# Kernel tuning notes

Hardware: AMD Instinct MI355X
Metric: run time of the kernel (lower is better)

The kernel has to match this reference:

```python
"""Hybrid diffusion / flow-matching backbone: one inference step of DEPTH layers,
serving a context pass (group i) and a denoising step (group ii) with shared weights.

Per layer (pre-norm; adaLN shift/scale/gate from SiLU(cond) @ w_mod + b_mod):
  h = RMSNorm(x) * (1 + scale1) + shift1
  [q | k | v | u | p] = h @ w_in              (one combined input projection)
  head group B: 2-D neighbourhood attention on (q, k, v), N_HEADS heads, learned 2-D relative bias
  head group A: bidirectional S5 complex-diagonal state space on u (32 groups x 16 ch, 64 states), then GLU
  head group C: multi-scale centred average pooling on p (windows 2/4/8/16) minus identity, per-group linear, per-channel scale
  x = x + gate1 * (concat(B, A, C) @ w_out)
  x = x + gate2 * SwiGLU(RMSNorm(x) * (1 + scale2) + shift2)
Final RMSNorm.
Context tokens use cond = c_ctx and read only context tokens; latent tokens use cond = c,
attend in one softmax to their grid neighbourhood plus all cached context keys, and start
each directional scan from the cached final context state of that direction.

Inputs:
  x_prompt  (BATCH, SEQ, D_MODEL)
  x_sample  (DEC_BATCH, DEC_SEQ, D_MODEL)   grid rows = DEC_SEQ // GRID_W
  c         (DEC_BATCH, D_MODEL)
  cache_k   (DEC_BATCH, DEPTH, N_HEADS, PAST_LEN, HEAD_DIM)
  cache_v   (DEC_BATCH, DEPTH, N_HEADS, PAST_LEN, HEAD_DIM)
  state_ssm (DEC_BATCH, DEPTH, 2, SSM_GROUPS, SSM_STATE, 2)   axes: direction (fwd, bwd), ..., (re, im)
  followed by the weights.
Returns (y_prompt, y_sample, new_cache_k, new_cache_v, new_state_ssm):
  y_prompt      (BATCH, SEQ, D_MODEL)
  y_sample      (DEC_BATCH, DEC_SEQ, D_MODEL)
  new_cache_k   (BATCH, DEPTH, N_HEADS, SEQ, HEAD_DIM)
  new_cache_v   (BATCH, DEPTH, N_HEADS, SEQ, HEAD_DIM)
  new_state_ssm (BATCH, DEPTH, 2, SSM_GROUPS, SSM_STATE, 2)
"""
import math, functools
import jax, jax.numpy as jnp
from jax import lax

D_MODEL = 2048
BATCH = 32
SEQ = 256
DEPTH = 2
DEC_BATCH = 2
DEC_SEQ = 2048
PAST_LEN = 512

GRID_W = 64
N_HEADS = D_MODEL // 128
HEAD_DIM = 64
ATTN_W = N_HEADS * HEAD_DIM
SSM_W = D_MODEL // 4
SSM_GROUP = 16
SSM_GROUPS = SSM_W // SSM_GROUP
SSM_STATE = 64
POOL_W = D_MODEL // 4
POOL_WINDOWS = (2, 4, 8, 16)
POOL_GROUP = POOL_W // len(POOL_WINDOWS)
IN_W = 3 * ATTN_W + SSM_W + POOL_W
SPLITS = (ATTN_W, 2 * ATTN_W, 3 * ATTN_W, 3 * ATTN_W + SSM_W)
WIN_ROWS_MAX = 8
WIN_COLS = 16
Q_BLOCK = 128
FFN_HIDDEN = ((8 * D_MODEL + 3 * 256 - 1) // (3 * 256)) * 256
RMS_EPS = 1e-6
NEG_INF = -1e30


def rms_norm(x, g):
    xf = x.astype(jnp.float32)
    y = xf * lax.rsqrt(jnp.mean(xf * xf, axis=-1, keepdims=True) + RMS_EPS)
    return (y * g.astype(jnp.float32)).astype(x.dtype)


def modulation(cond, w_mod, b_mod):
    m = jax.nn.silu(cond) @ w_mod + b_mod
    return [t[:, None, :] for t in jnp.split(m, 6, axis=-1)]


def to_heads(t):
    b, n, _ = t.shape
    return t.reshape(b, n, N_HEADS, HEAD_DIM).transpose(0, 2, 1, 3)


def from_heads(t):
    b, h, n, d = t.shape
    return t.transpose(0, 2, 1, 3).reshape(b, n, h * d)


def context_attention(q, k, v):
    b, h, n, d = q.shape
    qb = q.reshape(b, h, n // Q_BLOCK, Q_BLOCK, d).transpose(2, 0, 1, 3, 4)

    def block(qi):
        s = jnp.einsum('bhqd,bhkd->bhqk', qi, k).astype(jnp.float32) * HEAD_DIM ** -0.5
        p = jax.nn.softmax(s, axis=-1).astype(v.dtype)
        return jnp.einsum('bhqk,bhkd->bhqd', p, v)

    o = lax.map(block, qb)
    return o.transpose(1, 2, 0, 3, 4).reshape(b, h, n, d)


def latent_attention(q, k, v, ctx_k, ctx_v, rpb):
    f32 = jnp.float32
    b, h, n, d = q.shape
    rows = n // GRID_W
    wr = min(WIN_ROWS_MAX, rows)
    scale = HEAD_DIM ** -0.5
    qg = q.reshape(b, h, rows, GRID_W, d).transpose(2, 0, 1, 3, 4)
    kg = k.reshape(b, h, rows, GRID_W, d)
    vg = v.reshape(b, h, rows, GRID_W, d)
    cols = jnp.arange(GRID_W)
    col_start = jnp.clip(cols - WIN_COLS // 2, 0, GRID_W - WIN_COLS)
    col_mask = (cols[None, :] >= col_start[:, None]) & (cols[None, :] < col_start[:, None] + WIN_COLS)
    dc_idx = jnp.clip(cols[None, :] - cols[:, None], 1 - WIN_COLS, WIN_COLS - 1) + WIN_COLS - 1

    def row(args):
        r, qr = args
        rs = jnp.clip(r - wr // 2, 0, rows - wr)
        kb = lax.dynamic_slice_in_dim(kg, rs, wr, axis=2)
        vb = lax.dynamic_slice_in_dim(vg, rs, wr, axis=2)
        dr_idx = rs + jnp.arange(wr) - r + WIN_ROWS_MAX - 1
        bias = rpb[:, dr_idx[None, :, None], dc_idx[:, None, :]].astype(f32)
        s_loc = jnp.einsum('bhqd,bhrkd->bhqrk', qr, kb).astype(f32) * scale + bias
        s_loc = jnp.where(col_mask[:, None, :], s_loc, NEG_INF).reshape(b, h, GRID_W, wr * GRID_W)
        s_ctx = jnp.einsum('bhqd,bhld->bhql', qr, ctx_k).astype(f32) * scale
        p = jax.nn.softmax(jnp.concatenate([s_loc, s_ctx], axis=-1), axis=-1).astype(v.dtype)
        p_loc = p[..., :wr * GRID_W].reshape(b, h, GRID_W, wr, GRID_W)
        return (jnp.einsum('bhqrk,bhrkd->bhqd', p_loc, vb)
                + jnp.einsum('bhql,bhld->bhqd', p[..., wr * GRID_W:], ctx_v))

    o = lax.map(row, (jnp.arange(rows), qg))
    return o.transpose(1, 2, 0, 3, 4).reshape(b, h, n, d)


def _scan_combine(e1, e2):
    a1, b1 = e1
    a2, b2 = e2
    return a1 * a2, a2 * b1 + b2


def diag_scan(a_bar, bu, h0, reverse):
    a = jnp.broadcast_to(a_bar, bu.shape)
    a_cum, h = lax.associative_scan(_scan_combine, (a, bu), reverse=reverse, axis=1)
    return h + a_cum * h0[:, None]


def ssm_mixer(u, h0, a_re, a_im, log_dt, b_re, b_im, c_re, c_im, d_skip, w_glu, b_glu):
    f32 = jnp.float32
    bsz, n, _ = u.shape
    lam = lax.complex(a_re.astype(f32), a_im.astype(f32))
    dt = jnp.exp(log_dt.astype(f32))[..., None]
    a_bar = jnp.exp(lam * dt)
    b_bar = ((a_bar - 1.0) / lam)[..., None] * lax.complex(b_re.astype(f32), b_im.astype(f32))
    c_mat = lax.complex(c_re.astype(f32), c_im.astype(f32))
    uf = u.astype(f32)
    ug = uf.reshape(bsz, n, SSM_GROUPS, SSM_GROUP)
    y = d_skip.astype(f32) * uf
    finals = []
    for direction, rev in ((0, False), (1, True)):
        bu = jnp.einsum('btgm,gpm->btgp', ug, b_bar[direction])
        h = diag_scan(a_bar[direction], bu, h0[:, direction], rev)
        y = y + jnp.real(jnp.einsum('btgp,gmp->btgm', h, c_mat[direction])).reshape(bsz, n, SSM_W)
        finals.append(h[:, 0] if rev else h[:, -1])
    z = jax.nn.gelu(y).astype(u.dtype) @ w_glu + b_glu
    z_val, z_gate = jnp.split(z, 2, axis=-1)
    return z_val * jax.nn.sigmoid(z_gate), jnp.stack(finals, axis=1)


def pool_mixer(p, w_pool, pool_scale):
    f32 = jnp.float32
    bsz, n, _ = p.shape
    ng = len(POOL_WINDOWS)
    pf = p.astype(f32).reshape(bsz, n, ng, POOL_GROUP)
    csum = jnp.concatenate([jnp.zeros((bsz, 1, ng, POOL_GROUP), f32), jnp.cumsum(pf, axis=1)], axis=1)
    t = jnp.arange(n)[:, None]
    win = jnp.array(POOL_WINDOWS, dtype=jnp.int32)[None, :]
    lo = jnp.clip(t - win // 2, 0, n)
    hi = jnp.clip(t - win // 2 + win, 0, n)
    g_idx = jnp.arange(ng)[None, :]
    sums = csum[:, hi, g_idx] - csum[:, lo, g_idx]
    mixed = sums / (hi - lo).astype(f32)[None, :, :, None] - pf
    out = jnp.einsum('btgc,gcd->btgd', mixed, w_pool.astype(f32)).reshape(bsz, n, POOL_W)
    return (out * pool_scale.astype(f32)).astype(p.dtype)


def swiglu(h, w_in, w_out):
    g, u = jnp.split(h @ w_in, 2, axis=-1)
    return (jax.nn.silu(g) * u) @ w_out


def trunk_layer(x, cond, lp, attend, h0):
    sh1, sc1, g1, sh2, sc2, g2 = modulation(cond, lp['w_mod'], lp['b_mod'])
    h = rms_norm(x, lp['norm1_g']) * (1 + sc1) + sh1
    q, k, v, u, p = jnp.split(h @ lp['w_in'], SPLITS, axis=-1)
    q, k, v = to_heads(q), to_heads(k), to_heads(v)
    a_out = from_heads(attend(q, k, v))
    s_out, s_final = ssm_mixer(u, h0, lp['ssm_a_re'], lp['ssm_a_im'], lp['ssm_log_dt'],
                               lp['ssm_b_re'], lp['ssm_b_im'], lp['ssm_c_re'], lp['ssm_c_im'],
                               lp['ssm_d'], lp['ssm_w_glu'], lp['ssm_b_glu'])
    p_out = pool_mixer(p, lp['pool_w'], lp['pool_scale'])
    mixed = jnp.concatenate([a_out, s_out, p_out], axis=-1) @ lp['w_out']
    x = x + g1 * mixed
    h2 = rms_norm(x, lp['norm2_g']) * (1 + sc2) + sh2
    x = x + g2 * swiglu(h2, lp['ffn_w_in'], lp['ffn_w_out'])
    return x, k, v, s_final


def setup_inputs(seed: int = 0) -> dict:
    key = jax.random.key(seed)
    ks = jax.random.split(key, 32)
    f32 = jnp.float32
    L, D, G, P, M = DEPTH, D_MODEL, SSM_GROUPS, SSM_STATE, SSM_GROUP

    def nrm(k, shape, scale):
        return jax.random.normal(k, shape, f32) * scale

    n_idx = jnp.arange(P, dtype=f32)
    return {
        'x_prompt': nrm(ks[0], (BATCH, SEQ, D), 1.0),
        'x_sample': nrm(ks[1], (DEC_BATCH, DEC_SEQ, D), 1.0),
        'c': nrm(ks[2], (DEC_BATCH, D), 1.0),
        'cache_k': nrm(ks[3], (DEC_BATCH, L, N_HEADS, PAST_LEN, HEAD_DIM), 1.0),
        'cache_v': nrm(ks[4], (DEC_BATCH, L, N_HEADS, PAST_LEN, HEAD_DIM), 1.0),
        'state_ssm': nrm(ks[5], (DEC_BATCH, L, 2, G, P, 2), 0.5),
        'c_ctx': nrm(ks[6], (D,), 1.0),
        'w_mod': nrm(ks[7], (L, D, 6 * D), 0.5 * D ** -0.5),
        'b_mod': nrm(ks[8], (L, 6 * D), 0.01),
        'norm1_g': 1.0 + nrm(ks[9], (L, D), 0.1),
        'norm2_g': 1.0 + nrm(ks[10], (L, D), 0.1),
        'w_in': nrm(ks[11], (L, D, IN_W), D ** -0.5),
        'attn_rpb': nrm(ks[12], (L, N_HEADS, 2 * WIN_ROWS_MAX - 1, 2 * WIN_COLS - 1), 0.1),
        'ssm_a_re': -0.5 + nrm(ks[13], (L, 2, G, P), 0.01),
        'ssm_a_im': math.pi * n_idx + nrm(ks[14], (L, 2, G, P), 0.01),
        'ssm_log_dt': jax.random.uniform(ks[15], (L, 2, G), f32, math.log(1e-3), math.log(1e-1)),
        'ssm_b_re': nrm(ks[16], (L, 2, G, P, M), (2 * M) ** -0.5),
        'ssm_b_im': nrm(ks[17], (L, 2, G, P, M), (2 * M) ** -0.5),
        'ssm_c_re': nrm(ks[18], (L, 2, G, M, P), (2 * P) ** -0.5),
        'ssm_c_im': nrm(ks[19], (L, 2, G, M, P), (2 * P) ** -0.5),
        'ssm_d': nrm(ks[20], (L, SSM_W), 1.0),
        'ssm_w_glu': nrm(ks[21], (L, SSM_W, 2 * SSM_W), SSM_W ** -0.5),
        'ssm_b_glu': nrm(ks[22], (L, 2 * SSM_W), 0.01),
        'pool_w': nrm(ks[23], (L, len(POOL_WINDOWS), POOL_GROUP, POOL_GROUP), POOL_GROUP ** -0.5),
        'pool_scale': 1.0 + nrm(ks[24], (L, POOL_W), 0.1),
        'w_out': nrm(ks[25], (L, D, D), D ** -0.5),
        'ffn_w_in': nrm(ks[26], (L, D, 2 * FFN_HIDDEN), D ** -0.5),
        'ffn_w_out': nrm(ks[27], (L, FFN_HIDDEN, D), FFN_HIDDEN ** -0.5),
        'final_norm_g': 1.0 + nrm(ks[28], (D,), 0.1),
    }


def reference(x_prompt, x_sample, c, cache_k, cache_v, state_ssm, c_ctx, w_mod, b_mod,
              norm1_g, norm2_g, w_in, attn_rpb, ssm_a_re, ssm_a_im, ssm_log_dt,
              ssm_b_re, ssm_b_im, ssm_c_re, ssm_c_im, ssm_d, ssm_w_glu, ssm_b_glu,
              pool_w, pool_scale, w_out, ffn_w_in, ffn_w_out, final_norm_g):
    f32 = jnp.float32

    def layer_params(l):
        return {
            'w_mod': w_mod[l], 'b_mod': b_mod[l], 'norm1_g': norm1_g[l], 'norm2_g': norm2_g[l],
            'w_in': w_in[l], 'ssm_a_re': ssm_a_re[l], 'ssm_a_im': ssm_a_im[l],
            'ssm_log_dt': ssm_log_dt[l], 'ssm_b_re': ssm_b_re[l], 'ssm_b_im': ssm_b_im[l],
            'ssm_c_re': ssm_c_re[l], 'ssm_c_im': ssm_c_im[l], 'ssm_d': ssm_d[l],
            'ssm_w_glu': ssm_w_glu[l], 'ssm_b_glu': ssm_b_glu[l], 'pool_w': pool_w[l],
            'pool_scale': pool_scale[l], 'w_out': w_out[l], 'ffn_w_in': ffn_w_in[l],
            'ffn_w_out': ffn_w_out[l],
        }

    xp = x_prompt
    cond_ctx = c_ctx[None, :]
    h0_ctx = jnp.zeros((x_prompt.shape[0], 2, SSM_GROUPS, SSM_STATE), jnp.complex64)
    ks_out, vs_out, st_out = [], [], []
    for l in range(DEPTH):
        xp, k_l, v_l, fin = trunk_layer(xp, cond_ctx, layer_params(l), context_attention, h0_ctx)
        ks_out.append(k_l)
        vs_out.append(v_l)
        st_out.append(jnp.stack([jnp.real(fin), jnp.imag(fin)], axis=-1))
    y_prompt = rms_norm(xp, final_norm_g)
    new_cache_k = jnp.stack(ks_out, axis=1)
    new_cache_v = jnp.stack(vs_out, axis=1)
    new_state_ssm = jnp.stack(st_out, axis=1)

    xs = x_sample
    for l in range(DEPTH):
        st = state_ssm[:, l]
        h0 = lax.complex(st[..., 0].astype(f32), st[..., 1].astype(f32))
        attend = functools.partial(latent_attention, ctx_k=cache_k[:, l], ctx_v=cache_v[:, l], rpb=attn_rpb[l])
        xs, _, _, _ = trunk_layer(xs, c, layer_params(l), attend, h0)
    y_sample = rms_norm(xs, final_norm_g)

    return (y_prompt, y_sample, new_cache_k, new_cache_v, new_state_ssm)
```

## Files before the change

kernel.hip:

```cpp
#include <hip/hip_runtime.h>
#include <cstdio>
#include <cstdint>

#ifndef PHMASK
#define PHMASK 0xFFFF
#endif
#define PHON(k) (((PHMASK) >> (k)) & 1)
#ifndef MK_N_LAUNCHES
#define MK_N_LAUNCHES 1
#endif

namespace pg8 {
#define PG8_LAS __attribute__((address_space(3)))
typedef unsigned short bf16_t;
typedef short bf16x8 __attribute__((ext_vector_type(8)));
typedef float f32x4 __attribute__((ext_vector_type(4)));
typedef unsigned u32x4 __attribute__((ext_vector_type(4)));
constexpr int BM = 256, BK = 64, HALF = 128, HTB = HALF * BK * 2, STAGE_BYTES = 8 * HTB, NXCD = 8, WGM = 8;

__host__ __device__ __forceinline__ int lds_byte(int r, int c) { const int st = (r >> 4) * 2 + (c >> 5), rr = r & 15, cc = c & 31, ob = rr * 64 + cc * 2; return st * 1024 + (ob ^ (((ob >> 9) & 1) << 5)); }
__host__ __device__ __forceinline__ void stage_rc(int b, int& R, int& C) { const int st = b / 1024, sb = b % 1024, swz = sb ^ (((sb >> 9) & 1) << 5); R = (st >> 1) * 16 + swz / 64; C = (st & 1) * 32 + (swz % 64) / 2; }

struct Unit { int pm, pn; };
struct Gemm { const bf16_t* A; const bf16_t* Bt; int M, N, K; };

struct StaticOrder {
    int nM, nN, nwg, G, c;
    __host__ __device__ void init(int M, int N, int G_, int c_) { nM = M / BM; nN = N / BM; nwg = nM * nN; G = G_; c = c_; }
    __host__ __device__ bool next(int i, Unit& u) const {
        const long L = (long)i * G + c; if (L >= nwg) return false;
        int wgid = (int)L; { const int q = nwg / NXCD, r = nwg % NXCD, xcd = wgid % NXCD, off = wgid / NXCD; wgid = (xcd < r ? xcd * (q + 1) : r * (q + 1) + (xcd - r) * q) + off; }
        const int nig = WGM * nN, gid = wgid / nig, fm = gid * WGM, gsz = (nM - fm) < WGM ? (nM - fm) : WGM;
        u.pm = fm + ((wgid % nig) % gsz); u.pn = (wgid % nig) / gsz; return true;
    }
    __device__ __forceinline__ void a_ready(const Unit&) const {}
    __device__ __forceinline__ void done(const Unit&) const {}
};

__device__ __forceinline__ unsigned cvt_pk_bf16(float lo, float hi) { unsigned r; asm volatile("v_cvt_pk_bf16_f32 %0, %1, %2" : "=v"(r) : "v"(lo), "v"(hi)); return r; }

template <class Epi, class Sched, bool ALIGN_EPI = false, bool SP2 = false>
__device__ __forceinline__ void gemm_phase(PG8_LAS unsigned char* lds, const Gemm g, const Sched& S, const Epi& E, const int tid) {
    const int wid = __builtin_amdgcn_readfirstlane(tid >> 6), lane = tid & 63, wr = wid >> 2, wc = wid & 3, fr = lane & 15, fq = lane >> 4;
    const int K = g.K, nt = K / BK;
    unsigned voffA[2], voffB[2];
#pragma unroll
    for (int i = 0; i < 2; ++i) { int R, C; stage_rc(tid * 16 + i * 8192, R, C);
        voffA[i] = (unsigned)(R * K + C) * 2u; voffB[i] = (unsigned)(R * K + C) * 2u; }
    const size_t kstep = (size_t)(BK * 2);
    const size_t hstep = (size_t)HALF * K * 2;
    const size_t tstep = 2 * hstep;
    const unsigned ldsw = (unsigned)wid * 1024u;
    const int aoff = lds_byte(wr * 64 + fr, fq * 8), boff = lds_byte(wc * 32 + fr, fq * 8);
#define PG8_SA(b, h) (((b) * 2 + (h)) * HTB)
#define PG8_SB(b, h) ((4 + (b) * 2 + (h)) * HTB)
#define PG8_STAGE(bufoff, gbase, voff) do { _Pragma("unroll") for (int _i = 0; _i < 2; ++_i) \
        __builtin_amdgcn_global_load_lds((const unsigned*)((const char*)(gbase) + (voff)[_i]), (PG8_LAS unsigned*)(lds + (bufoff) + ldsw + _i * 8192), 16, 0, 0); } while (0)
#define PG8_LDA(dst, b, h) do { _Pragma("unroll") for (int m = 0; m < 4; ++m) _Pragma("unroll") for (int k = 0; k < 2; ++k) dst[m][k] = *(const PG8_LAS bf16x8*)(lds + PG8_SA(b, h) + aoff + m * 2048 + k * 1024); } while (0)
#define PG8_LDB(dst, b, h) do { _Pragma("unroll") for (int n = 0; n < 2; ++n) _Pragma("unroll") for (int k = 0; k < 2; ++k) dst[n][k] = *(const PG8_LAS bf16x8*)(lds + PG8_SB(b, h) + boff + n * 2048 + k * 1024); } while (0)
#define PG8_MMA(ai, bj, At, Bt) do { __builtin_amdgcn_s_setprio(1); _Pragma("unroll") for (int m = 0; m < 4; ++m) _Pragma("unroll") for (int n = 0; n < 2; ++n) _Pragma("unroll") for (int k = 0; k < 2; ++k) \
        acc[ai][bj][m][n] = __builtin_amdgcn_mfma_f32_16x16x32_bf16(Bt[n][k], At[m][k], acc[ai][bj][m][n], 0, 0, 0); __builtin_amdgcn_s_setprio(0); } while (0)
#define PG8_WAIT_V(n) asm volatile("s_waitcnt vmcnt(" #n ")" ::: "memory")
#define PG8_WAIT_L(n) asm volatile("s_waitcnt lgkmcnt(" #n ")" ::: "memory")
#define PG8_BAR __builtin_amdgcn_s_barrier()
#define PG8_SCHED __builtin_amdgcn_sched_barrier(0)
    Unit cur, nxt; int ui = 0;
    if (!S.next(0, cur)) return;
    f32x4 acc[2][2][4][2];
#pragma unroll
    for (int a = 0; a < 2; ++a)
#pragma unroll
        for (int b = 0; b < 2; ++b)
#pragma unroll
            for (int m = 0; m < 4; ++m)
#pragma unroll
                for (int n = 0; n < 2; ++n) acc[a][b][m][n] = (f32x4){0.f, 0.f, 0.f, 0.f};
    bf16x8 At[4][2], B0[2][2], B1[2][2];
    const char* cA = (const char*)g.A + (size_t)cur.pm * tstep; const char* cB = (const char*)g.Bt + (size_t)cur.pn * tstep;
    S.a_ready(cur);
    if constexpr (SP2) {
        PG8_STAGE(PG8_SB(0, 0), cB, voffB); PG8_STAGE(PG8_SB(0, 1), cB + hstep, voffB); PG8_STAGE(PG8_SA(0, 0), cA, voffA); PG8_STAGE(PG8_SA(0, 1), cA + hstep, voffA);
        if (wr == 1) PG8_BAR;
        PG8_WAIT_V(2); PG8_BAR;
        PG8_STAGE(PG8_SB(1, 0), cB + kstep, voffB); PG8_STAGE(PG8_SA(1, 0), cA + kstep, voffA); PG8_STAGE(PG8_SB(1, 1), cB + hstep + kstep, voffB);
        PG8_WAIT_V(6); PG8_BAR;
    } else {
        PG8_STAGE(PG8_SB(0, 0), cB, voffB); PG8_STAGE(PG8_SA(0, 0), cA, voffA); PG8_STAGE(PG8_SB(0, 1), cB + hstep, voffB); PG8_STAGE(PG8_SA(0, 1), cA + hstep, voffA);
        if (wr == 1) PG8_BAR;
        PG8_WAIT_V(4); PG8_BAR;
        PG8_STAGE(PG8_SB(1, 0), cB + kstep, voffB); PG8_STAGE(PG8_SA(1, 0), cA + kstep, voffA); PG8_STAGE(PG8_SB(1, 1), cB + hstep + kstep, voffB);
        PG8_WAIT_V(6); PG8_BAR;
    }
    for (;;) {
        const bool has_next = S.next(ui + 1, nxt);
        const char* nA = has_next ? (const char*)g.A + (size_t)nxt.pm * tstep : cA; const char* nB = has_next ? (const char*)g.Bt + (size_t)nxt.pn * tstep : cB;
        for (int t = 0; t < nt; t += 2) {
            const bool last = (t == nt - 2);
            const char* a1 = cA + (size_t)(t + 1) * kstep;
            const char* a2 = last ? nA : cA + (size_t)(t + 2) * kstep; const char* b2 = last ? nB : cB + (size_t)(t + 2) * kstep;
            const char* a3 = a2 + kstep; const char* b3 = b2 + kstep;
            if (last && has_next) S.a_ready(nxt);
            if constexpr (SP2) {
            PG8_LDB(B0, 0, 0); PG8_LDB(B1, 0, 1); PG8_SCHED; PG8_LDA(At, 0, 0); PG8_STAGE(PG8_SA(1, 1), a1 + hstep, voffA);
            PG8_WAIT_V(8); PG8_WAIT_L(0); PG8_BAR; PG8_MMA(0, 0, At, B0); PG8_MMA(0, 1, At, B1); PG8_BAR; PG8_SCHED;
            PG8_LDA(At, 0, 1); PG8_STAGE(PG8_SB(0, 0), b2, voffB); PG8_STAGE(PG8_SB(0, 1), b2 + hstep, voffB); PG8_STAGE(PG8_SA(0, 0), a2, voffA);
            PG8_WAIT_V(8); PG8_WAIT_L(0); PG8_BAR; PG8_MMA(1, 0, At, B0); PG8_MMA(1, 1, At, B1); PG8_BAR; PG8_SCHED;
            PG8_LDB(B0, 1, 0); PG8_LDB(B1, 1, 1); PG8_SCHED; PG8_LDA(At, 1, 0); PG8_STAGE(PG8_SA(0, 1), a2 + hstep, voffA);
            PG8_WAIT_V(8); PG8_WAIT_L(0); PG8_BAR; PG8_MMA(0, 0, At, B0); PG8_MMA(0, 1, At, B1); PG8_BAR; PG8_SCHED;
            PG8_LDA(At, 1, 1); PG8_STAGE(PG8_SB(1, 0), b3, voffB); PG8_STAGE(PG8_SB(1, 1), b3 + hstep, voffB); PG8_STAGE(PG8_SA(1, 0), a3, voffA);
            PG8_WAIT_V(8); PG8_WAIT_L(0); PG8_BAR; PG8_MMA(1, 0, At, B0); PG8_MMA(1, 1, At, B1); PG8_BAR; PG8_SCHED;
            } else {
            PG8_LDB(B0, 0, 0); PG8_SCHED; PG8_LDA(At, 0, 0); PG8_STAGE(PG8_SA(1, 1), a1 + hstep, voffA);
            PG8_WAIT_L(8); PG8_BAR; PG8_WAIT_L(0); PG8_MMA(0, 0, At, B0); PG8_BAR; PG8_SCHED;
            PG8_LDB(B1, 0, 1); PG8_STAGE(PG8_SB(0, 0), b2, voffB);
            PG8_BAR; PG8_WAIT_L(0); PG8_MMA(0, 1, At, B1); PG8_BAR;
            PG8_LDA(At, 0, 1); PG8_STAGE(PG8_SA(0, 0), a2, voffA);
            PG8_BAR; PG8_WAIT_L(0); PG8_MMA(1, 0, At, B0); PG8_BAR; PG8_SCHED;
            PG8_STAGE(PG8_SB(0, 1), b2 + hstep, voffB);
            PG8_WAIT_V(6); PG8_BAR; PG8_MMA(1, 1, At, B1); PG8_BAR;
            PG8_LDB(B0, 1, 0); PG8_SCHED; PG8_LDA(At, 1, 0); PG8_STAGE(PG8_SA(0, 1), a2 + hstep, voffA);
            PG8_WAIT_L(8); PG8_BAR; PG8_WAIT_L(0); PG8_MMA(0, 0, At, B0); PG8_BAR; PG8_SCHED;
            PG8_LDB(B1, 1, 1); PG8_STAGE(PG8_SB(1, 0), b3, voffB);
            PG8_BAR; PG8_WAIT_L(0); PG8_MMA(0, 1, At, B1); PG8_BAR;
            PG8_LDA(At, 1, 1); PG8_STAGE(PG8_SA(1, 0), a3, voffA);
            PG8_BAR; PG8_WAIT_L(0); PG8_MMA(1, 0, At, B0); PG8_BAR; PG8_SCHED;
            PG8_STAGE(PG8_SB(1, 1), b3 + hstep, voffB);
            PG8_WAIT_V(6); PG8_BAR; PG8_MMA(1, 1, At, B1); PG8_BAR;
            }
        }
        if constexpr (ALIGN_EPI) { if (wr == 0) PG8_BAR; }
        E(acc, cur, wr, wc, fr, fq); S.done(cur);
        if (!has_next) break;
#pragma unroll
        for (int a = 0; a < 2; ++a)
#pragma unroll
            for (int b = 0; b < 2; ++b)
#pragma unroll
                for (int m = 0; m < 4; ++m)
#pragma unroll
                    for (int n = 0; n < 2; ++n) acc[a][b][m][n] = (f32x4){0.f, 0.f, 0.f, 0.f};
        cur = nxt; cA = nA; cB = nB; ++ui;
        if constexpr (ALIGN_EPI) { if (wr == 1) PG8_BAR; }
    }
    PG8_WAIT_V(0);
    if constexpr (!ALIGN_EPI) { if (wr == 0) PG8_BAR; }
    PG8_BAR;
#undef PG8_SA
#undef PG8_SB
#undef PG8_STAGE
#undef PG8_LDA
#undef PG8_LDB
#undef PG8_MMA
#undef PG8_WAIT_V
#undef PG8_WAIT_L
#undef PG8_BAR
#undef PG8_SCHED
}
}

constexpr int D = 2048, NCTX = 8192, NLAT = 4096, MTOK = NCTX + NLAT;
constexpr int DEPTH = 2, NH = 16, HD = 64, ATTW = 1024, SSMW = 512, POOLW = 512, INW = 4096, FFH = 5632;
constexpr int SEQ = 256, DSEQ = 2048, PAST = 512, GW = 64;
constexpr float RMS_EPS = 1e-6f;
constexpr float LOG2E = 1.4426950408889634f;
constexpr float QSCALE = 0.125f * LOG2E;

constexpr size_t OUT_YP = 0, OUT_YS = (size_t)NCTX * D, OUT_CK = OUT_YS + (size_t)NLAT * D, OUT_CV = OUT_CK + (size_t)32 * 2 * 16 * 256 * 64, OUT_ST = OUT_CV + (size_t)32 * 2 * 16 * 256 * 64;

constexpr size_t MiB = 1u << 20;
constexpr size_t WS_CTL = 0, CTL_ZERO_BYTES = 1 * MiB;
constexpr size_t WS_MODP = 1 * MiB;
constexpr size_t WS_MODF = 6 * MiB;
constexpr size_t WS_KC = 8 * MiB;
constexpr size_t WS_CVT = 12 * MiB;
constexpr size_t WS_WIN = 16 * MiB;
constexpr size_t WS_WOUT = 48 * MiB;
constexpr size_t WS_WFI = 64 * MiB;
constexpr size_t WS_WFO = 152 * MiB;
constexpr size_t WS_WGLU = 196 * MiB;
constexpr size_t WS_H = 200 * MiB;
constexpr size_t WS_QH = 248 * MiB, WS_KH = 272 * MiB, WS_VT = 296 * MiB;
constexpr size_t WS_UB = 320 * MiB, WS_PB = 344 * MiB, WS_YF = 368 * MiB, WS_YB = 392 * MiB;
constexpr size_t WS_YA = 416 * MiB;
constexpr size_t WS_CAT = 428 * MiB;
constexpr size_t WS_XA = 476 * MiB;
constexpr size_t WS_HID = 572 * MiB;
constexpr size_t WS_END = 704 * MiB;
constexpr int CW_BAR = 4096;

constexpr int RING_BYTES = 131072;
constexpr int LDSCTL_OFF = 139264, MISC_OFF = LDSCTL_OFF + 320;
constexpr int LDS_BYTES = 147456;

#define GAS __attribute__((address_space(1)))
#define LAS __attribute__((address_space(3)))
typedef unsigned short bf16;
typedef unsigned v4u __attribute__((ext_vector_type(4)));
typedef unsigned v2u __attribute__((ext_vector_type(2)));
typedef float f32x4 __attribute__((ext_vector_type(4)));
typedef float f32x2 __attribute__((ext_vector_type(2)));
typedef short bf16x8 __attribute__((ext_vector_type(8)));
#define LDS_WAIT() asm volatile("s_waitcnt lgkmcnt(0)" ::: "memory")
#define VM_WAIT() asm volatile("s_waitcnt vmcnt(0)" ::: "memory")
__device__ __forceinline__ unsigned f2bf(float f) { unsigned u = __builtin_bit_cast(unsigned, f); return (u + 0x7fffu + ((u >> 16) & 1u)) >> 16; }
__device__ __forceinline__ unsigned pk2(float lo, float hi) { return pg8::cvt_pk_bf16(lo, hi); }

#define XB_TMO      128
#define XB_XCNT(j)  (256  + 64 * (j))
#define XB_XSUB(j)  (1280 + 64 * (j))
#define XB_XGEN(j)  (2304 + 64 * (j))
#define XB_TOP      3328
#define XB_TOPGEN   3392
#define XCD_BAR_WORDS 3456
#define XB_SPIN_CAP (1u << 18)
__device__ __forceinline__ unsigned xb_ld(unsigned* p)              { return __hip_atomic_load(p, __ATOMIC_RELAXED, __HIP_MEMORY_SCOPE_AGENT); }
__device__ __forceinline__ unsigned xb_add(unsigned* p, unsigned v) { return __hip_atomic_fetch_add(p, v, __ATOMIC_RELAXED, __HIP_MEMORY_SCOPE_AGENT); }
__device__ __forceinline__ unsigned xb_xcc_id() { return (unsigned)__builtin_amdgcn_s_getreg((3 << 11) | 20) & 0xFu; }
#define XB_SPIN(cond, bar) do { unsigned _sp = 0; while (cond) { __builtin_amdgcn_s_sleep(1); \
    if ((++_sp & 255u) == 0u) { if (xb_ld(&(bar)[XB_TMO])) break; if (_sp > XB_SPIN_CAP) { atomicAdd(&(bar)[XB_TMO], 1u); break; } } } } while (0)
struct XcdBarrier { unsigned* bar; unsigned x; volatile LAS unsigned* st; };
__device__ __forceinline__ XcdBarrier xcd_barrier_post(unsigned* bar, volatile LAS unsigned* st) {
    XcdBarrier b; b.bar = bar; b.x = xb_xcc_id(); b.st = st;
    if (threadIdx.x == 0) (void)xb_add(&bar[XB_XCNT(b.x)], 1u);
    return b;
}
__device__ __forceinline__ void xcd_barrier_complete(unsigned* bar, unsigned x, unsigned& nloc, unsigned& nx) {
    const unsigned G = gridDim.x * gridDim.y * gridDim.z;
    unsigned sum, cnt, mine, sp = 0u;
    for (;;) {
        sum = 0u; cnt = 0u; mine = 0u;
#pragma unroll
        for (unsigned j = 0; j < 16; ++j) { const unsigned c = xb_ld(&bar[XB_XCNT(j)]); sum += c; cnt += (c > 0u) ? 1u : 0u; mine = (j == x) ? c : mine; }
        if (sum == G) break;
        __builtin_amdgcn_s_sleep(1);
        if ((++sp & 255u) == 0u) { if (xb_ld(&bar[XB_TMO])) break; if (sp > XB_SPIN_CAP) { atomicAdd(&bar[XB_TMO], 1u); break; } }
    }
    nloc = mine > 0u ? mine : 1u; nx = cnt > 0u ? cnt : 1u;
}
__device__ __forceinline__ void xcd_barrier(const XcdBarrier& b) {
    asm volatile("s_waitcnt vmcnt(0)" ::: "memory");
    __syncthreads();
    if (threadIdx.x == 0) {
        unsigned* bar = b.bar;
        __builtin_amdgcn_s_waitcnt(0);
        unsigned nloc = b.st[0], nx = b.st[1];
        if (nloc == 0u) { xcd_barrier_complete(bar, b.x, nloc, nx); b.st[0] = nloc; b.st[1] = nx; }
        const unsigned old = xb_add(&bar[XB_XSUB(b.x)], 1u);
        const unsigned gen = old / nloc;
        if (old + 1u == (gen + 1u) * nloc) {
            __builtin_amdgcn_fence(__ATOMIC_RELEASE, "agent");
            asm volatile("s_waitcnt vmcnt(0)" ::: "memory");
            const unsigned og = xb_add(&bar[XB_TOP], 1u);
            const unsigned tg = og / nx;
            if (og + 1u == (tg + 1u) * nx) xb_add(&bar[XB_TOPGEN], 1u);
            else XB_SPIN(xb_ld(&bar[XB_TOPGEN]) == tg, bar);
            __builtin_amdgcn_fence(__ATOMIC_ACQUIRE, "agent");
            xb_add(&bar[XB_XGEN(b.x)], 1u);
            asm volatile("s_waitcnt vmcnt(0)" ::: "memory");
        } else {
            XB_SPIN(xb_ld(&bar[XB_XGEN(b.x)]) == gen, bar);
            __builtin_amdgcn_fence(__ATOMIC_ACQUIRE, "agent");
            asm volatile("s_waitcnt vmcnt(0)" ::: "memory");
        }
    }
    __syncthreads();
}

struct Args { const float* in[29]; float* out; unsigned char* ws; int ph_lo, ph_hi; };
enum { I_XP = 0, I_XS, I_C, I_CK, I_CV, I_ST, I_CCTX, I_WMOD, I_BMOD, I_N1G, I_N2G, I_WIN, I_RPB, I_ARE, I_AIM, I_LDT, I_BRE, I_BIM, I_CRE, I_CIM, I_SD, I_WGLU, I_BGLU,
       I_POOLW, I_POOLS, I_WOUT, I_WFI, I_WFO, I_FNG };

__device__ __forceinline__ float wave_sum(float v) {
#pragma unroll
    for (int o = 1; o < 64; o <<= 1) v += __shfl_xor(v, o);
    return v;
}
__device__ __forceinline__ int invperm32(int s) { return 16 * ((s >> 2) & 1) + 4 * (s >> 3) + (s & 3); }
__device__ __forceinline__ int bt_row(int s, int kind, int HS) {
    int d = s;
    if (kind == 1) { const int half = s >= HS ? 1 : 0; const int j = s - half * HS; d = (j >> 7) * 256 + half * 128 + (j & 127); }
    return (d & ~31) + invperm32(d & 31);
}
__device__ __forceinline__ size_t hrow(int row, int h) {
    if (row < NCTX) return ((size_t)((row >> 8) * 16 + h) << 8) + (size_t)(row & 255);
    const int r = row - NCTX; return (size_t)NCTX * 16 + ((size_t)((r >> 11) * 16 + h) << 11) + (size_t)(r & 2047);
}
__device__ __forceinline__ size_t vtidx(int row, int h, int d) {
    if (row < NCTX) return (((size_t)((row >> 8) * 16 + h) * 64 + d) << 8) + (size_t)(row & 255);
    const int r = row - NCTX; return (size_t)NCTX * 1024 + (((size_t)((r >> 11) * 16 + h) * 64 + d) << 11) + (size_t)(r & 2047);
}
__device__ __forceinline__ int cond_of_row(int row) { return row < NCTX ? 0 : 1 + ((row - NCTX) >> 11); }

__device__ __forceinline__ void transpose_item(const float* W, int ldw, int K, bf16* WT, int kind, int HS, LAS float* scr, int kb, int nb, int lane) {
    const int k0 = 64 * kb, n0 = 64 * nb;
    f32x4 v[16];
#pragma unroll
    for (int i = 0; i < 16; ++i) { const int kk = 4 * i + (lane >> 4); v[i] = *(const f32x4*)(W + (size_t)(k0 + kk) * ldw + n0 + 4 * (lane & 15)); }
#pragma unroll
    for (int i = 0; i < 16; ++i) { const int kk = 4 * i + (lane >> 4); LAS float* s = scr + kk * 65 + 4 * (lane & 15); s[0] = v[i][0]; s[1] = v[i][1]; s[2] = v[i][2]; s[3] = v[i][3]; }
    LDS_WAIT(); asm volatile("" ::: "memory");
    const int c = lane & 7;
#pragma unroll
    for (int j = 0; j < 8; ++j) { const int n = (lane >> 3) + 8 * j; const LAS float* s = scr + (8 * c) * 65 + n;
        v4u o; o.x = pk2(s[0 * 65], s[1 * 65]); o.y = pk2(s[2 * 65], s[3 * 65]); o.z = pk2(s[4 * 65], s[5 * 65]); o.w = pk2(s[6 * 65], s[7 * 65]);
        const int dr = bt_row(n0 + n, kind, HS);
        *(v4u*)(WT + (size_t)dr * K + k0 + 8 * c) = o; }
    LDS_WAIT(); asm volatile("" ::: "memory");
}
__device__ __forceinline__ void fold_item(const float* win_l, const float* pw_l, const float* ps_l, bf16* WT, int g, int kb, int lane) {
    const int k0 = 8 * kb;
    float a0[8], a1[8];
#pragma unroll
    for (int k = 0; k < 8; ++k) { a0[k] = 0.f; a1[k] = 0.f; }
    const float* wg = pw_l + (size_t)g * 128 * 128;
    for (int c = 0; c < 128; ++c) {
        const float b0 = wg[c * 128 + lane], b1 = wg[c * 128 + 64 + lane];
#pragma unroll
        for (int k = 0; k < 8; ++k) { const float a = win_l[(size_t)(k0 + k) * INW + 3584 + 128 * g + c]; a0[k] += a * b0; a1[k] += a * b1; }
    }
    const float s0 = ps_l[128 * g + lane], s1 = ps_l[128 * g + 64 + lane];
    v4u o0, o1;
    o0.x = pk2(a0[0] * s0, a0[1] * s0); o0.y = pk2(a0[2] * s0, a0[3] * s0); o0.z = pk2(a0[4] * s0, a0[5] * s0); o0.w = pk2(a0[6] * s0, a0[7] * s0);
    o1.x = pk2(a1[0] * s1, a1[1] * s1); o1.y = pk2(a1[2] * s1, a1[3] * s1); o1.z = pk2(a1[4] * s1, a1[5] * s1); o1.w = pk2(a1[6] * s1, a1[7] * s1);
    *(v4u*)(WT + (size_t)bt_row(3584 + 128 * g + lane, 0, 0) * D + k0) = o0;
    *(v4u*)(WT + (size_t)bt_row(3584 + 128 * g + 64 + lane, 0, 0) * D + k0) = o1;
}
__device__ __forceinline__ void modp_item(const float* wmod, const float* cvec, const float* cctx, float* modp, int l, int kc, int wcol, int lane) {
    const int col4 = wcol * 64 + lane;
    f32x4 a0 = {0.f, 0.f, 0.f, 0.f}, a1 = a0, a2 = a0;
    const float* wp = wmod + ((size_t)l * D + (size_t)kc * 128) * (6 * D) + 4 * col4;
#pragma unroll 8
    for (int k = 0; k < 128; ++k) {
        const int kk = kc * 128 + k;
        const f32x4 w = *(const f32x4*)(wp + (size_t)k * (6 * D));
        const float c0 = cctx[kk], c1 = cvec[kk], c2 = cvec[D + kk];
        const float s0 = c0 / (1.f + __expf(-c0)), s1 = c1 / (1.f + __expf(-c1)), s2 = c2 / (1.f + __expf(-c2));
        a0 += w * s0; a1 += w * s1; a2 += w * s2;
    }
    float* o = modp + ((size_t)(l * 16 + kc) * 3) * (6 * D) + 4 * col4;
    *(f32x4*)(o) = a0; *(f32x4*)(o + 6 * D) = a1; *(f32x4*)(o + 12 * D) = a2;
}

__device__ __forceinline__ void norm_row(const float* xrow, const float* gain, const float* shv, const float* scv, bf16* obf, float* of32, int lane) {
    f32x4 v[8]; float s = 0.f;
#pragma unroll
    for (int j = 0; j < 8; ++j) { v[j] = *(const f32x4*)(xrow + 4 * (64 * j + lane)); s += (v[j][0] * v[j][0] + v[j][1] * v[j][1]) + (v[j][2] * v[j][2] + v[j][3] * v[j][3]); }
    const float rstd = 1.0f / sqrtf(wave_sum(s) * (1.f / D) + RMS_EPS);
#pragma unroll
    for (int j = 0; j < 8; ++j) {
        const int c = 4 * (64 * j + lane);
        const f32x4 g = *(const f32x4*)(gain + c);
        f32x4 y = v[j] * rstd * g;
        if (obf) {
            const f32x4 sc = *(const f32x4*)(scv + c), sh = *(const f32x4*)(shv + c);
            y = y * (sc + 1.0f) + sh;
            v2u o; o.x = pk2(y[0], y[1]); o.y = pk2(y[2], y[3]);
            *(v2u*)(obf + c) = o;
        } else {
            *(f32x4*)(of32 + c) = y;
        }
    }
}

using pg8::Unit;
struct EpiIn {
    bf16 *qh, *kh, *vt; float *ub, *pb, *outk, *outv; int layer;
    static constexpr bool PERM = false, AFTER_DRAIN = false;
    __device__ __forceinline__ void operator()(const f32x4 (&acc)[2][2][4][2], const Unit& u, int wr, int wc, int fr, int fq) const {
        const int pn = u.pn, seg = pn >> 2;
#pragma unroll
        for (int ai = 0; ai < 2; ++ai)
#pragma unroll
            for (int m = 0; m < 4; ++m) {
                const int row = u.pm * 256 + ai * 128 + wr * 64 + m * 16 + fr;
#pragma unroll
                for (int bj = 0; bj < 2; ++bj) {
                    const f32x4 v0 = acc[ai][bj][m][0], v1 = acc[ai][bj][m][1];
                    const int cl = (pn & 3) * 256 + bj * 128 + wc * 32 + 8 * fq;
                    if (seg == 0) {
                        const int h = cl >> 6, d = cl & 63;
                        v4u w; w.x = pk2(v0[0] * QSCALE, v0[1] * QSCALE); w.y = pk2(v0[2] * QSCALE, v0[3] * QSCALE); w.z = pk2(v1[0] * QSCALE, v1[1] * QSCALE); w.w = pk2(v1[2] * QSCALE, v1[3] * QSCALE);
                        *(v4u*)(qh + hrow(row, h) * 64 + d) = w;
                    } else if (seg == 1) {
                        const int h = cl >> 6, d = cl & 63;
                        v4u w; w.x = pk2(v0[0], v0[1]); w.y = pk2(v0[2], v0[3]); w.z = pk2(v1[0], v1[1]); w.w = pk2(v1[2], v1[3]);
                        *(v4u*)(kh + hrow(row, h) * 64 + d) = w;
                        if (row < NCTX) { float* o = outk + ((((size_t)(row >> 8) * 2 + layer) * 16 + h) * 256 + (row & 255)) * 64 + d; *(f32x4*)o = v0; *(f32x4*)(o + 4) = v1; }
                    } else if (seg == 2) {
                        const int h = cl >> 6, d = cl & 63;
                        const size_t b0 = vtidx(row, h, d); const size_t st = row < NCTX ? 256 : 2048;
                        vt[b0] = (bf16)f2bf(v0[0]); vt[b0 + st] = (bf16)f2bf(v0[1]); vt[b0 + 2 * st] = (bf16)f2bf(v0[2]); vt[b0 + 3 * st] = (bf16)f2bf(v0[3]);
                        vt[b0 + 4 * st] = (bf16)f2bf(v1[0]); vt[b0 + 5 * st] = (bf16)f2bf(v1[1]); vt[b0 + 6 * st] = (bf16)f2bf(v1[2]); vt[b0 + 7 * st] = (bf16)f2bf(v1[3]);
                        if (row < NCTX) { float* o = outv + ((((size_t)(row >> 8) * 2 + layer) * 16 + h) * 256 + (row & 255)) * 64 + d; *(f32x4*)o = v0; *(f32x4*)(o + 4) = v1; }
                    } else {
                        float* o = (cl < 512 ? ub + (size_t)row * 512 + cl : pb + (size_t)row * 512 + (cl - 512));
                        *(f32x4*)o = v0; *(f32x4*)(o + 4) = v1;
                    }
                }
            }
    }
};
struct EpiGlu {
    bf16* cat; const float* bias;
    static constexpr bool PERM = false, AFTER_DRAIN = false;
    __device__ __forceinline__ void operator()(const f32x4 (&acc)[2][2][4][2], const Unit& u, int wr, int wc, int fr, int fq) const {
        const int j0 = u.pn * 128 + wc * 32 + 8 * fq;
        const f32x4 bv0 = *(const f32x4*)(bias + j0), bv1 = *(const f32x4*)(bias + j0 + 4), bg0 = *(const f32x4*)(bias + 512 + j0), bg1 = *(const f32x4*)(bias + 512 + j0 + 4);
#pragma unroll
        for (int ai = 0; ai < 2; ++ai)
#pragma unroll
            for (int m = 0; m < 4; ++m) {
                const int row = u.pm * 256 + ai * 128 + wr * 64 + m * 16 + fr;
                const f32x4 a0 = acc[ai][0][m][0] + bv0, a1 = acc[ai][0][m][1] + bv1, g0 = acc[ai][1][m][0] + bg0, g1 = acc[ai][1][m][1] + bg1;
                float r[8];
#pragma unroll
                for (int i = 0; i < 4; ++i) { r[i] = a0[i] / (1.f + __expf(-g0[i])); r[4 + i] = a1[i] / (1.f + __expf(-g1[i])); }
                v4u w; w.x = pk2(r[0], r[1]); w.y = pk2(r[2], r[3]); w.z = pk2(r[4], r[5]); w.w = pk2(r[6], r[7]);
                *(v4u*)(cat + (size_t)row * D + 1024 + j0) = w;
            }
    }
};
struct EpiRes {
    const float* xin_ctx; const float* xin_lat; float* xo; const float* gate;
    static constexpr bool PERM = false, AFTER_DRAIN = false;
    __device__ __forceinline__ void operator()(const f32x4 (&acc)[2][2][4][2], const Unit& u, int wr, int wc, int fr, int fq) const {
        const int row0 = u.pm * 256;
        const float* gp = gate + (size_t)cond_of_row(row0) * (6 * D);
        const float* xi = row0 < NCTX ? xin_ctx + (size_t)row0 * D : xin_lat + (size_t)(row0 - NCTX) * D;
        float* xout = xo + (size_t)row0 * D;
#pragma unroll
        for (int bj = 0; bj < 2; ++bj) {
            const int col = u.pn * 256 + bj * 128 + wc * 32 + 8 * fq;
            const f32x4 g0 = *(const f32x4*)(gp + col), g1 = *(const f32x4*)(gp + col + 4);
#pragma unroll
            for (int ai = 0; ai < 2; ++ai)
#pragma unroll
                for (int m = 0; m < 4; ++m) {
                    const size_t off = (size_t)(ai * 128 + wr * 64 + m * 16 + fr) * D + col;
                    const f32x4 x0 = *(const f32x4*)(xi + off), x1 = *(const f32x4*)(xi + off + 4);
                    *(f32x4*)(xout + off) = x0 + g0 * acc[ai][bj][m][0];
                    *(f32x4*)(xout + off + 4) = x1 + g1 * acc[ai][bj][m][1];
                }
        }
    }
};
struct EpiSwi {
    bf16* hid;
    static constexpr bool PERM = false, AFTER_DRAIN = false;
    __device__ __forceinline__ void operator()(const f32x4 (&acc)[2][2][4][2], const Unit& u, int wr, int wc, int fr, int fq) const {
        const int j0 = u.pn * 128 + wc * 32 + 8 * fq;
#pragma unroll
        for (int ai = 0; ai < 2; ++ai)
#pragma unroll
            for (int m = 0; m < 4; ++m) {
                const int row = u.pm * 256 + ai * 128 + wr * 64 + m * 16 + fr;
                const f32x4 g0 = acc[ai][0][m][0], g1 = acc[ai][0][m][1], u0 = acc[ai][1][m][0], u1 = acc[ai][1][m][1];
                float r[8];
#pragma unroll
                for (int i = 0; i < 4; ++i) { r[i] = g0[i] / (1.f + __expf(-g0[i])) * u0[i]; r[4 + i] = g1[i] / (1.f + __expf(-g1[i])) * u1[i]; }
                v4u w; w.x = pk2(r[0], r[1]); w.y = pk2(r[2], r[3]); w.z = pk2(r[4], r[5]); w.w = pk2(r[6], r[7]);
                *(v4u*)(hid + (size_t)row * FFH + j0) = w;
            }
    }
};

#define MFMA16(a, b, c) __builtin_amdgcn_mfma_f32_16x16x32_bf16((a), (b), (c), 0, 0, 0)
template <bool LOCAL, class KP, class VP, class BIAS>
__device__ __forceinline__ void attn_chunk(const bf16x8 (&qf)[2], const KP& kp, const VP& vp, const BIAS& biasf, float& m_run, float& l_run, f32x4 (&o)[4]) {
    f32x4 s[8][2];
#pragma unroll
    for (int p = 0; p < 8; ++p)
#pragma unroll
        for (int blk = 0; blk < 2; ++blk) {
            const bf16* kr = kp(p, blk);
            const bf16x8 a0 = *(const bf16x8*)(kr), a1 = *(const bf16x8*)(kr + 32);
            f32x4 z = {0.f, 0.f, 0.f, 0.f};
            z = MFMA16(a0, qf[0], z); z = MFMA16(a1, qf[1], z);
            s[p][blk] = z;
        }
    if (LOCAL) {
#pragma unroll
        for (int p = 0; p < 8; ++p)
#pragma unroll
            for (int blk = 0; blk < 2; ++blk)
#pragma unroll
                for (int r = 0; r < 4; ++r) s[p][blk][r] = biasf(p, blk, r, s[p][blk][r]);
    }
    float mx = s[0][0][0];
#pragma unroll
    for (int p = 0; p < 8; ++p)
#pragma unroll
        for (int blk = 0; blk < 2; ++blk)
#pragma unroll
            for (int r = 0; r < 4; ++r) mx = fmaxf(mx, s[p][blk][r]);
    mx = fmaxf(mx, __shfl_xor(mx, 16)); mx = fmaxf(mx, __shfl_xor(mx, 32));
    const float m_new = fmaxf(m_run, mx);
    const float alpha = __builtin_amdgcn_exp2f(m_run - m_new);
    l_run *= alpha;
#pragma unroll
    for (int db = 0; db < 4; ++db) o[db] = o[db] * alpha;
    m_run = m_new;
    float ls = 0.f;
    bf16x8 pb[8];
#pragma unroll
    for (int p = 0; p < 8; ++p) {
        float e[8];
#pragma unroll
        for (int blk = 0; blk < 2; ++blk)
#pragma unroll
            for (int r = 0; r < 4; ++r) { e[blk * 4 + r] = __builtin_amdgcn_exp2f(s[p][blk][r] - m_new); ls += e[blk * 4 + r]; }
        v4u w; w.x = pk2(e[0], e[1]); w.y = pk2(e[2], e[3]); w.z = pk2(e[4], e[5]); w.w = pk2(e[6], e[7]);
        pb[p] = __builtin_bit_cast(bf16x8, w);
    }
    l_run += ls;
#pragma unroll
    for (int p = 0; p < 8; ++p)
#pragma unroll
        for (int db = 0; db < 4; ++db) {
            const bf16x8 vf = *(const bf16x8*)(vp(p, db));
            o[db] = MFMA16(vf, pb[p], o[db]);
        }
}
__device__ __forceinline__ void attn_store(bf16* cat, int qrow, int h, int g, float l_run, const f32x4 (&o)[4]) {
    float l = l_run; l += __shfl_xor(l, 16); l += __shfl_xor(l, 32);
    const float inv = 1.0f / l;
    bf16* op = cat + (size_t)qrow * D + h * 64 + 4 * g;
#pragma unroll
    for (int db = 0; db < 4; ++db) { v2u w; w.x = pk2(o[db][0] * inv, o[db][1] * inv); w.y = pk2(o[db][2] * inv, o[db][3] * inv); *(v2u*)(op + 16 * db) = w; }
}
__device__ __forceinline__ void attn_ctx_wave(const bf16* qh, const bf16* kh, const bf16* vt, bf16* cat, int b, int h, int qb, int lane) {
    const int i = lane & 15, g = lane >> 4;
    const size_t hb = ((size_t)(b * 16 + h)) << 8;
    const bf16* qp = qh + (hb + qb * 16 + i) * 64 + 8 * g;
    bf16x8 qf[2]; qf[0] = *(const bf16x8*)qp; qf[1] = *(const bf16x8*)(qp + 32);
    const bf16* kbase = kh + (hb + 8 * (i >> 2) + (i & 3)) * 64 + 8 * g;
    const bf16* vbase = vt + (((size_t)(b * 16 + h) * 64 + i) << 8) + 8 * g;
    float m_run = -INFINITY, l_run = 0.f; f32x4 o[4];
#pragma unroll
    for (int db = 0; db < 4; ++db) o[db] = (f32x4){0.f, 0.f, 0.f, 0.f};
    auto kp = [&](int p, int blk) { return kbase + (32 * p + 4 * blk) * 64; };
    auto vp = [&](int p, int db) { return vbase + (size_t)(16 * db) * 256 + 32 * p; };
    auto nb = [&](int, int, int, float v) { return v; };
    attn_chunk<false>(qf, kp, vp, nb, m_run, l_run, o);
    attn_store(cat, b * 256 + qb * 16 + i, h, g, l_run, o);
}
__device__ __forceinline__ void attn_lat_wave(const bf16* qh, const bf16* kh, const bf16* vt, const bf16* kc, const bf16* cvt, const float* rpb_lh, bf16* cat,
                                              int layer, int b, int h, int r, int cq, int lane) {
    const int i = lane & 15, g = lane >> 4;
    const int c0 = 16 * cq;
    const int cs0 = (cq == 0) ? 0 : (cq == 1) ? 8 : (cq == 2) ? 24 : 32;
    const int rs = min(max(r - 4, 0), 24);
    const size_t hb = (size_t)NCTX * 16 + (((size_t)(b * 16 + h)) << 11);
    const int tq = r * 64 + c0 + i;
    const bf16* qp = qh + (hb + tq) * 64 + 8 * g;
    bf16x8 qf[2]; qf[0] = *(const bf16x8*)qp; qf[1] = *(const bf16x8*)(qp + 32);
    float m_run = -INFINITY, l_run = 0.f; f32x4 o[4];
#pragma unroll
    for (int db = 0; db < 4; ++db) o[db] = (f32x4){0.f, 0.f, 0.f, 0.f};
    auto nb = [&](int, int, int, float v) { return v; };
    const size_t cb = ((size_t)(b * 2 + layer) * 16 + h);
    const bf16* ckbase = kc + (cb * 512 + 8 * (i >> 2) + (i & 3)) * 64 + 8 * g;
    const bf16* cvbase = cvt + (cb * 64 + i) * 512 + 8 * g;
#pragma unroll 1
    for (int ch = 0; ch < 2; ++ch) {
        auto kp = [&](int p, int blk) { return ckbase + (256 * ch + 32 * p + 4 * blk) * 64; };
        auto vp = [&](int p, int db) { return cvbase + (size_t)(16 * db) * 512 + 256 * ch + 32 * p; };
        attn_chunk<false>(qf, kp, vp, nb, m_run, l_run, o);
    }
    {
        const bf16* kbase = kh + (hb + (size_t)rs * 64 + cs0 + 8 * (i >> 2) + (i & 3)) * 64 + 8 * g;
        const bf16* vbase = vt + (size_t)NCTX * 1024 + (((size_t)(b * 16 + h) * 64 + i) << 11) + (size_t)rs * 64 + cs0 + 8 * g;
        auto kp = [&](int p, int blk) { return kbase + (64 * p + 4 * blk) * 64; };
        auto vp = [&](int p, int db) { return vbase + (size_t)(16 * db) * 2048 + 64 * p; };
        const int c = c0 + i;
        const int cst = min(max(c - 8, 0), 48);
        auto bf = [&](int p, int blk, int rr, float v) {
            const int kcol = cs0 + 8 * g + 4 * blk + rr;
            const int dr = rs + p - r + 7;
            const int dc = min(max(kcol - c, -15), 15) + 15;
            const float bias = rpb_lh[dr * 31 + dc] * LOG2E;
            return (kcol >= cst && kcol < cst + 16) ? v + bias : -1e30f;
        };
        attn_chunk<true>(qf, kp, vp, bf, m_run, l_run, o);
    }
    attn_store(cat, NCTX + b * 2048 + tq, h, g, l_run, o);
}

struct SsmPar { float are, aim; float bbr[16], bbi[16]; bf16x8 cf[4]; };
__device__ __forceinline__ void ssm_params(SsmPar& P, const Args& a, int layer, int dir, int g, int lane) {
    const int ldg = (layer * 2 + dir) * 32 + g;
    const float lre = a.in[I_ARE][(size_t)ldg * 64 + lane], lim = a.in[I_AIM][(size_t)ldg * 64 + lane];
    const float dt = expf(a.in[I_LDT][ldg]);
    const float mag = expf(lre * dt);
    float ang = lim * dt;
    const float kq = rintf(ang * 0.15915494309189535f);
    ang = fmaf(-kq, 6.2831854820251465f, ang); ang = fmaf(-kq, -1.7484555e-07f, ang);
    const float sn = sinf(ang), cs = cosf(ang);
    P.are = mag * cs; P.aim = mag * sn;
    const float xr = P.are - 1.0f, xi = P.aim, den = 1.0f / (lre * lre + lim * lim);
    const float cr = (xr * lre + xi * lim) * den, ci = (xi * lre - xr * lim) * den;
    const float* br = a.in[I_BRE] + ((size_t)ldg * 64 + lane) * 16; const float* bi = a.in[I_BIM] + ((size_t)ldg * 64 + lane) * 16;
#pragma unroll
    for (int q = 0; q < 4; ++q) {
        const f32x4 r4 = *(const f32x4*)(br + 4 * q), i4 = *(const f32x4*)(bi + 4 * q);
#pragma unroll
        for (int e = 0; e < 4; ++e) { P.bbr[4 * q + e] = cr * r4[e] - ci * i4[e]; P.bbi[4 * q + e] = cr * i4[e] + ci * r4[e]; }
    }
    const int m = lane & 15, gq = lane >> 4;
    const float* cre = a.in[I_CRE] + ((size_t)ldg * 16 + m) * 64; const float* cim = a.in[I_CIM] + ((size_t)ldg * 16 + m) * 64;
#pragma unroll
    for (int s = 0; s < 4; ++s) {
        const int p0 = 16 * s + 4 * gq;
        const f32x4 r4 = *(const f32x4*)(cre + p0), i4 = *(const f32x4*)(cim + p0);
        v4u w; w.x = pk2(r4[0], -i4[0]); w.y = pk2(r4[1], -i4[1]); w.z = pk2(r4[2], -i4[2]); w.w = pk2(r4[3], -i4[3]);
        P.cf[s] = __builtin_bit_cast(bf16x8, w);
    }
}
template <bool DO_Y>
__device__ __forceinline__ void ssm_scan256(const SsmPar& P, const float* ub, float* ybuf, int row0, int dir, int g, float& hr, float& hi, LAS float* ulds, LAS unsigned* hb, int lane) {
    const int col = lane & 15, gq = lane >> 4;
#pragma unroll 1
    for (int half = 0; half < 2; ++half) {
        const int tok_lo = dir ? 128 * (1 - half) : 128 * half;
        LDS_WAIT();
#pragma unroll
        for (int q = 0; q < 8; ++q) {
            const int j = 16 * q + (lane >> 2), c4 = lane & 3;
            const f32x4 v = *(const f32x4*)(ub + (size_t)(row0 + tok_lo + j) * 512 + g * 16 + 4 * c4);
            *(LAS f32x4*)(ulds + j * 16 + 4 * c4) = v;
        }
        LDS_WAIT(); asm volatile("" ::: "memory");
#pragma unroll 1
        for (int sb = 0; sb < 8; ++sb) {
#pragma unroll
            for (int i = 0; i < 16; ++i) {
                const int j = dir ? 127 - (16 * sb + i) : 16 * sb + i;
                const LAS f32x4* up = (const LAS f32x4*)(ulds + j * 16);
                const f32x4 u0 = up[0], u1 = up[1], u2 = up[2], u3 = up[3];
                float br0 = P.bbr[0] * u0[0], bi0 = P.bbi[0] * u0[0], br1 = P.bbr[1] * u0[1], bi1 = P.bbi[1] * u0[1];
                br0 = fmaf(P.bbr[2], u0[2], br0); bi0 = fmaf(P.bbi[2], u0[2], bi0); br1 = fmaf(P.bbr[3], u0[3], br1); bi1 = fmaf(P.bbi[3], u0[3], bi1);
                br0 = fmaf(P.bbr[4], u1[0], br0); bi0 = fmaf(P.bbi[4], u1[0], bi0); br1 = fmaf(P.bbr[5], u1[1], br1); bi1 = fmaf(P.bbi[5], u1[1], bi1);
                br0 = fmaf(P.bbr[6], u1[2], br0); bi0 = fmaf(P.bbi[6], u1[2], bi0); br1 = fmaf(P.bbr[7], u1[3], br1); bi1 = fmaf(P.bbi[7], u1[3], bi1);
                br0 = fmaf(P.bbr[8], u2[0], br0); bi0 = fmaf(P.bbi[8], u2[0], bi0); br1 = fmaf(P.bbr[9], u2[1], br1); bi1 = fmaf(P.bbi[9], u2[1], bi1);
                br0 = fmaf(P.bbr[10], u2[2], br0); bi0 = fmaf(P.bbi[10], u2[2], bi0); br1 = fmaf(P.bbr[11], u2[3], br1); bi1 = fmaf(P.bbi[11], u2[3], bi1);
                br0 = fmaf(P.bbr[12], u3[0], br0); bi0 = fmaf(P.bbi[12], u3[0], bi0); br1 = fmaf(P.bbr[13], u3[1], br1); bi1 = fmaf(P.bbi[13], u3[1], bi1);
                br0 = fmaf(P.bbr[14], u3[2], br0); bi0 = fmaf(P.bbi[14], u3[2], bi0); br1 = fmaf(P.bbr[15], u3[3], br1); bi1 = fmaf(P.bbi[15], u3[3], bi1);
                const float nr = fmaf(P.are, hr, fmaf(-P.aim, hi, br0 + br1));
                const float ni = fmaf(P.are, hi, fmaf(P.aim, hr, bi0 + bi1));
                hr = nr; hi = ni;
                if (DO_Y) hb[(j & 15) * 68 + lane] = pk2(hr, hi);
            }
            if (DO_Y) {
                LDS_WAIT(); asm volatile("" ::: "memory");
                f32x4 y = {0.f, 0.f, 0.f, 0.f};
#pragma unroll
                for (int s = 0; s < 4; ++s) {
                    const bf16x8 bfr = *(const LAS bf16x8*)((const LAS unsigned char*)hb + col * 272 + (32 * s + 8 * gq) * 2);
                    y = MFMA16(P.cf[s], bfr, y);
                }
                const int jb = dir ? 127 - (16 * sb + 15) : 16 * sb;
                *(f32x4*)(ybuf + (size_t)(row0 + tok_lo + jb + col) * 512 + g * 16 + 4 * gq) = y;
                LDS_WAIT(); asm volatile("" ::: "memory");
            }
        }
    }
}

constexpr int NPH = 3 + 9 * DEPTH;
__global__ void __launch_bounds__(512, 2) mega_fwd(Args args) {
    extern __shared__ __attribute__((aligned(16))) unsigned char lds_raw[];
    LAS unsigned char* lds = (LAS unsigned char*)lds_raw;
    volatile LAS unsigned* MISC = (volatile LAS unsigned*)(lds + MISC_OFF);
    const int tid0 = threadIdx.x;
    const int G = gridDim.x;
    for (int u = tid0; u < (LDS_BYTES - LDSCTL_OFF) / 4; u += 512) ((LAS unsigned*)(lds + LDSCTL_OFF))[u] = 0u;
    __syncthreads();
    XcdBarrier bar; bar.bar = (unsigned*)(args.ws + WS_CTL) + CW_BAR; bar.x = 0; bar.st = nullptr;
    const bool multi = (args.ph_hi - args.ph_lo) > 1;
    if (multi) bar = xcd_barrier_post((unsigned*)(args.ws + WS_CTL) + CW_BAR, MISC + 8);

#pragma unroll 1
    for (int ph = args.ph_lo; ph < args.ph_hi; ++ph) {
        const int layer = ph < 3 ? 0 : (ph - 3) / 9;
        const int kind = ph < 3 ? ph : 3 + (ph - 3) % 9;
        int tid = threadIdx.x; asm volatile("" : "+v"(tid));
        const int lane = tid & 63, wave = __builtin_amdgcn_readfirstlane(tid >> 6);
        int bx = blockIdx.x; asm volatile("" : "+s"(bx));
        const int vcu = (G % 8 == 0) ? (bx % 8) * (G / 8) + bx / 8 : bx;
        const int gw = vcu * 8 + wave, NGW = G * 8;
        size_t opq = 0; asm volatile("" : "+s"(opq));
        unsigned char* ws = args.ws + opq;
        float* modp = (float*)(ws + WS_MODP); float* modf = (float*)(ws + WS_MODF);
        bf16* kcb = (bf16*)(ws + WS_KC); bf16* cvt = (bf16*)(ws + WS_CVT);
        bf16* Hb = (bf16*)(ws + WS_H); bf16* QH = (bf16*)(ws + WS_QH); bf16* KH = (bf16*)(ws + WS_KH); bf16* VT = (bf16*)(ws + WS_VT);
        float* UB = (float*)(ws + WS_UB); float* PB = (float*)(ws + WS_PB); float* YF = (float*)(ws + WS_YF); float* YB = (float*)(ws + WS_YB);
        bf16* YA = (bf16*)(ws + WS_YA); bf16* CAT = (bf16*)(ws + WS_CAT); float* XA = (float*)(ws + WS_XA); bf16* HID = (bf16*)(ws + WS_HID);
        bf16* WIN = (bf16*)(ws + WS_WIN) + (size_t)layer * INW * D;
        bf16* WOUT = (bf16*)(ws + WS_WOUT) + (size_t)layer * D * D;
        bf16* WFI = (bf16*)(ws + WS_WFI) + (size_t)layer * 2 * FFH * D;
        bf16* WFO = (bf16*)(ws + WS_WFO) + (size_t)layer * D * FFH;
        bf16* WGLU = (bf16*)(ws + WS_WGLU) + (size_t)layer * 1024 * 512;
        const float* modl = modf + (size_t)layer * 3 * (6 * D);

        if (PHON(0) && kind == 0) {
            LAS float* scr = (LAS float*)(lds + wave * 16640);
            constexpr int N_MODP = 2 * 16 * 48;
            constexpr int T_IN = 32 * 56, T_OUT = 32 * 32, T_FI = 32 * 176, T_FO = 88 * 32, T_GLU = 8 * 16, T_L = T_IN + T_OUT + T_FI + T_FO + T_GLU;
            constexpr int N_FOLD = 2 * 4 * 256, N_CACHE = 4096;
            constexpr int NITEMS = N_MODP + 2 * T_L + N_FOLD + 2 * N_CACHE;
            for (int it = gw; it < NITEMS; it += NGW) {
                int r = it;
                if (r < N_MODP) { const int l = r / 768, q = r % 768; modp_item(args.in[I_WMOD], args.in[I_C], args.in[I_CCTX], modp, l, q / 48, q % 48, lane); continue; } r -= N_MODP;
                if (r < 2 * T_L) {
                    const int l = r / T_L; r %= T_L;
                    if (r < T_IN) { transpose_item(args.in[I_WIN] + (size_t)l * D * INW, INW, D, (bf16*)(ws + WS_WIN) + (size_t)l * INW * D, 0, 0, scr, r / 56, r % 56, lane); continue; } r -= T_IN;
                    if (r < T_OUT) { transpose_item(args.in[I_WOUT] + (size_t)l * D * D, D, D, (bf16*)(ws + WS_WOUT) + (size_t)l * D * D, 0, 0, scr, r / 32, r % 32, lane); continue; } r -= T_OUT;
                    if (r < T_FI) { transpose_item(args.in[I_WFI] + (size_t)l * D * 2 * FFH, 2 * FFH, D, (bf16*)(ws + WS_WFI) + (size_t)l * 2 * FFH * D, 1, FFH, scr, r / 176, r % 176, lane); continue; } r -= T_FI;
                    if (r < T_FO) { transpose_item(args.in[I_WFO] + (size_t)l * FFH * D, D, FFH, (bf16*)(ws + WS_WFO) + (size_t)l * D * FFH, 0, 0, scr, r / 32, r % 32, lane); continue; } r -= T_FO;
                    transpose_item(args.in[I_WGLU] + (size_t)l * 512 * 1024, 1024, 512, (bf16*)(ws + WS_WGLU) + (size_t)l * 1024 * 512, 1, 512, scr, r / 16, r % 16, lane); continue;
                }
                r -= 2 * T_L;
                if (r < N_FOLD) { const int l = r / 1024, q = r % 1024; fold_item(args.in[I_WIN] + (size_t)l * D * INW, args.in[I_POOLW] + (size_t)l * 4 * 128 * 128, args.in[I_POOLS] + (size_t)l * 512,
                                                                              (bf16*)(ws + WS_WIN) + (size_t)l * INW * D, q / 256, q % 256, lane); continue; }
                r -= N_FOLD;
                if (r < N_CACHE) {
                    const size_t e = (size_t)r * 512 + lane * 8;
                    const f32x4 a0 = *(const f32x4*)(args.in[I_CK] + e), a1 = *(const f32x4*)(args.in[I_CK] + e + 4);
                    v4u w; w.x = pk2(a0[0], a0[1]); w.y = pk2(a0[2], a0[3]); w.z = pk2(a1[0], a1[1]); w.w = pk2(a1[2], a1[3]);
                    *(v4u*)(kcb + e) = w; continue;
                }
                r -= N_CACHE;
                {
                    const int blh = r >> 6, rem = r & 63, dgrp = rem >> 3, tg = rem & 7;
                    const int t0 = tg * 64 + lane;
                    const float* src = args.in[I_CV] + ((size_t)blh * 512 + t0) * 64 + dgrp * 8;
                    const f32x4 a0 = *(const f32x4*)src, a1 = *(const f32x4*)(src + 4);
                    bf16* dst = cvt + ((size_t)blh * 64 + dgrp * 8) * 512 + t0;
                    dst[0] = (bf16)f2bf(a0[0]); dst[512] = (bf16)f2bf(a0[1]); dst[1024] = (bf16)f2bf(a0[2]); dst[1536] = (bf16)f2bf(a0[3]);
                    dst[2048] = (bf16)f2bf(a1[0]); dst[2560] = (bf16)f2bf(a1[1]); dst[3072] = (bf16)f2bf(a1[2]); dst[3584] = (bf16)f2bf(a1[3]);
                }
            }
        } else if (PHON(1) && kind == 1) {
            for (int e = bx * 512 + tid; e < 2 * 3 * 6 * D; e += G * 512) {
                const int l = e / (3 * 6 * D), rj = e % (3 * 6 * D), rr = rj / (6 * D), j = rj % (6 * D);
                float s = args.in[I_BMOD][(size_t)l * 6 * D + j];
#pragma unroll
                for (int kc = 0; kc < 16; ++kc) s += modp[((size_t)(l * 16 + kc) * 3 + rr) * (6 * D) + j];
                modf[e] = s;
            }
        } else if (PHON(2) && (kind == 2 || kind == 8 || kind == 11)) {
            const bool fin = (kind == 11 && layer == DEPTH - 1);
            const int nl = (kind == 11) ? layer + 1 : layer;
            const int which = (kind == 8) ? 3 : 0;
            for (int row = gw; row < MTOK; row += NGW) {
                const float* xr = (kind == 2) ? (row < NCTX ? args.in[I_XP] + (size_t)row * D : args.in[I_XS] + (size_t)(row - NCTX) * D) : XA + (size_t)row * D;
                if (fin) { norm_row(xr, args.in[I_FNG], nullptr, nullptr, nullptr, args.out + (size_t)row * D, lane); }
                else {
                    const float* mrow = modf + ((size_t)nl * 3 + cond_of_row(row)) * (6 * D);
                    const float* gain = (kind == 8 ? args.in[I_N2G] : args.in[I_N1G]) + (size_t)nl * D;
                    norm_row(xr, gain, mrow + which * D, mrow + (which + 1) * D, Hb + (size_t)row * D, nullptr, lane);
                }
            }
        } else if (PHON(3) && kind == 3) {
            pg8::Gemm g{Hb, WIN, MTOK, INW, D}; pg8::StaticOrder S; S.init(MTOK, INW, G, bx);
            EpiIn E{QH, KH, VT, UB, PB, args.out + OUT_CK, args.out + OUT_CV, layer};
            pg8::gemm_phase<EpiIn, pg8::StaticOrder, true, true>(lds, g, S, E, tid);
        } else if (PHON(4) && kind == 4) {
            constexpr int T_SL = 128, T_AL = 512, T_SC = 256, T_AC = 1024, T_PL = 384, T_ALL = T_SL + T_AL + T_SC + T_AC + T_PL;
            LAS float* ulds = (LAS float*)(lds + wave * 8192);
            LAS unsigned* hbuf = (LAS unsigned*)(lds + 65536 + wave * 4352);
            LAS float* Fl = (LAS float*)(lds + 65536 + 8 * 4352);
            for (int task = bx; task < T_ALL; task += G) {
                int r = task;
                int tl = lane; asm volatile("" : "+v"(tl));
                const int tidl = wave * 64 + tl;
                if (r < T_SL) {
                    const int b = r >> 6, g = (r >> 1) & 31, dir = r & 1, c = wave;
                    SsmPar P; ssm_params(P, args, layer, dir, g, tl);
                    const int row0 = NCTX + b * 2048 + 256 * c;
                    float hr = 0.f, hi = 0.f;
                    ssm_scan256<false>(P, UB, nullptr, row0, dir, g, hr, hi, ulds, hbuf, tl);
                    Fl[(c * 64 + tl) * 2] = hr; Fl[(c * 64 + tl) * 2 + 1] = hi;
                    __syncthreads();
                    float pr = P.are, pi = P.aim;
#pragma unroll
                    for (int q = 0; q < 8; ++q) { const float nr = pr * pr - pi * pi, ni = 2.f * pr * pi; pr = nr; pi = ni; }
                    const float* st = args.in[I_ST] + ((((size_t)(b * 2 + layer) * 2 + dir) * 32 + g) * 64 + tl) * 2;
                    hr = st[0]; hi = st[1];
                    if (dir == 0) { for (int cc = 0; cc < c; ++cc) { const float fr_ = Fl[(cc * 64 + tl) * 2], fi_ = Fl[(cc * 64 + tl) * 2 + 1]; const float nr = pr * hr - pi * hi + fr_, ni = pr * hi + pi * hr + fi_; hr = nr; hi = ni; } }
                    else { for (int cc = 7; cc > c; --cc) { const float fr_ = Fl[(cc * 64 + tl) * 2], fi_ = Fl[(cc * 64 + tl) * 2 + 1]; const float nr = pr * hr - pi * hi + fr_, ni = pr * hi + pi * hr + fi_; hr = nr; hi = ni; } }
                    ssm_scan256<true>(P, UB, dir ? YB : YF, row0, dir, g, hr, hi, ulds, hbuf, tl);
                    __syncthreads();
                    continue;
                }
                r -= T_SL;
                if (r < T_AL) {
                    const int b = r >> 8, h = (r >> 4) & 15, rp = r & 15;
                    attn_lat_wave(QH, KH, VT, kcb, cvt, args.in[I_RPB] + ((size_t)layer * 16 + h) * 15 * 31, CAT, layer, b, h, 2 * rp + (wave >> 2), wave & 3, tl);
                    continue;
                }
                r -= T_AL;
                if (r < T_SC) {
                    const int item = r * 8 + wave; const int b = item >> 6, g = (item >> 1) & 31, dir = item & 1;
                    SsmPar P; ssm_params(P, args, layer, dir, g, tl);
                    float hr = 0.f, hi = 0.f;
                    ssm_scan256<true>(P, UB, dir ? YB : YF, b * 256, dir, g, hr, hi, ulds, hbuf, tl);
                    float* so = args.out + OUT_ST + ((((size_t)(b * 2 + layer) * 2 + dir) * 32 + g) * 64 + tl) * 2;
                    *(f32x2*)so = (f32x2){hr, hi};
                    continue;
                }
                r -= T_SC;
                if (r < T_AC) {
                    const int b = r >> 5, h = (r >> 1) & 15, half = r & 1;
                    attn_ctx_wave(QH, KH, VT, CAT, b, h, half * 8 + wave, tl);
                    continue;
                }
                r -= T_AC;
                {
                    const int row0 = r * 32; const int ch = tidl; const int win = 2 << (ch >> 7);
                    const int seq0 = row0 < NCTX ? (row0 & ~255) : NCTX + ((row0 - NCTX) & ~2047);
                    const int n = row0 < NCTX ? 256 : 2048;
                    for (int i = 0; i < 32; ++i) {
                        const int t = row0 + i - seq0;
                        const int lo = max(t - win / 2, 0), hi2 = min(t - win / 2 + win, n);
                        float s = 0.f;
                        for (int q = lo; q < hi2; ++q) s += PB[(size_t)(seq0 + q) * 512 + ch];
                        const float v = s / (float)(hi2 - lo) - PB[(size_t)(row0 + i) * 512 + ch];
                        CAT[(size_t)(row0 + i) * D + 1536 + ch] = (bf16)f2bf(v);
                    }
                }
            }
        } else if (PHON(5) && kind == 5) {
            const float* dsk = args.in[I_SD] + (size_t)layer * 512;
            for (size_t e4 = (size_t)bx * 512 + tid; e4 < (size_t)MTOK * 128; e4 += (size_t)G * 512) {
                const int c4 = (int)(e4 & 127) * 4;
                const f32x4 u = *(const f32x4*)(UB + e4 * 4), yf = *(const f32x4*)(YF + e4 * 4), yb = *(const f32x4*)(YB + e4 * 4), dd = *(const f32x4*)(dsk + c4);
                float o[4];
#pragma unroll
                for (int i = 0; i < 4; ++i) { const float x = dd[i] * u[i] + yf[i] + yb[i]; const float z = 0.7978845608028654f * (x + 0.044715f * x * x * x); o[i] = x / (1.f + __expf(-2.f * z)); }
                v2u w; w.x = pk2(o[0], o[1]); w.y = pk2(o[2], o[3]);
                *(v2u*)(YA + e4 * 4) = w;
            }
        } else if (PHON(6) && kind == 6) {
            pg8::Gemm g{YA, WGLU, MTOK, 1024, 512}; pg8::StaticOrder S; S.init(MTOK, 1024, G, bx);
            EpiGlu E{CAT, args.in[I_BGLU] + (size_t)layer * 1024};
            pg8::gemm_phase<EpiGlu, pg8::StaticOrder, true, true>(lds, g, S, E, tid);
        } else if (PHON(7) && kind == 7) {
            pg8::Gemm g{CAT, WOUT, MTOK, D, D}; pg8::StaticOrder S; S.init(MTOK, D, G, bx);
            EpiRes E{layer == 0 ? args.in[I_XP] : XA, layer == 0 ? args.in[I_XS] : XA + (size_t)NCTX * D, XA, modl + 2 * D};
            pg8::gemm_phase<EpiRes, pg8::StaticOrder, true, true>(lds, g, S, E, tid);
        } else if (PHON(9) && kind == 9) {
            pg8::Gemm g{Hb, WFI, MTOK, 2 * FFH, D}; pg8::StaticOrder S; S.init(MTOK, 2 * FFH, G, bx);
            EpiSwi E{HID};
            pg8::gemm_phase<EpiSwi, pg8::StaticOrder, true, true>(lds, g, S, E, tid);
        } else if (PHON(10) && kind == 10) {
            pg8::Gemm g{HID, WFO, MTOK, D, FFH}; pg8::StaticOrder S; S.init(MTOK, D, G, bx);
            EpiRes E{XA, XA + (size_t)NCTX * D, XA, modl + 5 * D};
            pg8::gemm_phase<EpiRes, pg8::StaticOrder, true, true>(lds, g, S, E, tid);
        }
        if (ph + 1 < args.ph_hi) xcd_barrier(bar);
    }
}

extern "C" void kernel_launch(void* const* d_in, const int* in_sizes, int n_in, void* d_out, int out_size, void* d_ws, size_t ws_size, hipStream_t stream) {
    static int grid = 0;
    if (grid == 0) {
        if (n_in != 29 || ws_size < WS_END) { fprintf(stderr, "kernel_launch: need 29 inputs and >= %zu bytes of workspace; got %d, %zu\n", (size_t)WS_END, n_in, ws_size); grid = -1; return; }
        int dev = 0, cus = 0;
        if (hipGetDevice(&dev) != hipSuccess || hipDeviceGetAttribute(&cus, hipDeviceAttributeMultiprocessorCount, dev) != hipSuccess) { grid = -1; return; }
        if (hipFuncSetAttribute((const void*)mega_fwd, hipFuncAttributeMaxDynamicSharedMemorySize, LDS_BYTES) != hipSuccess) { fprintf(stderr, "kernel_launch: hipFuncSetAttribute failed\n"); grid = -1; return; }
        (void)hipGetLastError();
        grid = cus;
    }
    if (grid < 0) return;
    (void)hipMemsetAsync((char*)d_ws + WS_CTL, 0, CTL_ZERO_BYTES, stream);
    Args a{};
    for (int i = 0; i < 29; ++i) a.in[i] = (const float*)d_in[i];
    a.out = (float*)d_out; a.ws = (unsigned char*)d_ws;
#if MK_N_LAUNCHES == 1
    a.ph_lo = 0; a.ph_hi = NPH;
    hipLaunchKernelGGL(mega_fwd, dim3(grid), dim3(512), LDS_BYTES, stream, a);
#else
    for (int p = 0; p < NPH; ++p) { a.ph_lo = p; a.ph_hi = p + 1; hipLaunchKernelGGL(mega_fwd, dim3(grid), dim3(512), LDS_BYTES, stream, a); }
#endif
}
```

Baseline: 3.581 ms.

## Stage attention K/V in LDS, MFMA-based SSM input projection, dynamic task queue

Attention tasks now load the context K/V chunks cooperatively into LDS as whole-workgroup tasks and read MFMA fragments from LDS, where each wave previously gathered them from global memory. The SSM scan computes B·u with bf16 MFMA using split hi/lo inputs instead of scalar FMAs. The mixed phase 4 uses an atomic work queue with reordered task types, pooling is specialised per window size, and replay and mask debug macros are added. This adds bf16 rounding in the SSM input path and extra workgroup barriers.

```diff
diff --git a/kernel.hip b/kernel.hip
--- a/kernel.hip
+++ b/kernel.hip
@@ -6,6 +6,15 @@
 #define PHMASK 0xFFFF
 #endif
 #define PHON(k) (((PHMASK) >> (k)) & 1)
+#ifndef REPMASK
+#define REPMASK 0
+#endif
+#ifndef MIXMASK
+#define MIXMASK 31
+#endif
+#ifndef REPLAYER
+#define REPLAYER -1
+#endif
 #ifndef MK_N_LAUNCHES
 #define MK_N_LAUNCHES 1
 #endif
@@ -186,7 +195,7 @@
 constexpr size_t WS_XA = 476 * MiB;
 constexpr size_t WS_HID = 572 * MiB;
 constexpr size_t WS_END = 704 * MiB;
-constexpr int CW_BAR = 4096;
+constexpr int CW_BAR = 4096, CW_TASK = 512;
 
 constexpr int RING_BYTES = 131072;
 constexpr int LDSCTL_OFF = 139264, MISC_OFF = LDSCTL_OFF + 320;
@@ -417,6 +426,7 @@
                 for (int i = 0; i < 4; ++i) { r[i] = a0[i] / (1.f + __expf(-g0[i])); r[4 + i] = a1[i] / (1.f + __expf(-g1[i])); }
                 v4u w; w.x = pk2(r[0], r[1]); w.y = pk2(r[2], r[3]); w.z = pk2(r[4], r[5]); w.w = pk2(r[6], r[7]);
                 *(v4u*)(cat + (size_t)row * D + 1024 + j0) = w;
+                asm volatile("" ::: "memory");
             }
     }
 };
@@ -440,6 +450,7 @@
                     const f32x4 x0 = *(const f32x4*)(xi + off), x1 = *(const f32x4*)(xi + off + 4);
                     *(f32x4*)(xout + off) = x0 + g0 * acc[ai][bj][m][0];
                     *(f32x4*)(xout + off + 4) = x1 + g1 * acc[ai][bj][m][1];
+                    if (m & 1) asm volatile("" ::: "memory");
                 }
         }
     }
@@ -460,22 +471,22 @@
                 for (int i = 0; i < 4; ++i) { r[i] = g0[i] / (1.f + __expf(-g0[i])) * u0[i]; r[4 + i] = g1[i] / (1.f + __expf(-g1[i])) * u1[i]; }
                 v4u w; w.x = pk2(r[0], r[1]); w.y = pk2(r[2], r[3]); w.z = pk2(r[4], r[5]); w.w = pk2(r[6], r[7]);
                 *(v4u*)(hid + (size_t)row * FFH + j0) = w;
+                asm volatile("" ::: "memory");
             }
     }
 };
 
 #define MFMA16(a, b, c) __builtin_amdgcn_mfma_f32_16x16x32_bf16((a), (b), (c), 0, 0, 0)
-template <bool LOCAL, class KP, class VP, class BIAS>
-__device__ __forceinline__ void attn_chunk(const bf16x8 (&qf)[2], const KP& kp, const VP& vp, const BIAS& biasf, float& m_run, float& l_run, f32x4 (&o)[4]) {
+constexpr int AK_PITCH = 144, AV_OFF = 256 * AK_PITCH, AV_PITCH = 528, ACHUNK_BYTES = AV_OFF + 64 * AV_PITCH;
+template <bool LOCAL, class KF, class VF, class BIAS>
+__device__ __forceinline__ void attn_chunk(const bf16x8 (&qf)[2], const KF& kf, const VF& vf, const BIAS& biasf, float& m_run, float& l_run, f32x4 (&o)[4]) {
     f32x4 s[8][2];
 #pragma unroll
     for (int p = 0; p < 8; ++p)
 #pragma unroll
         for (int blk = 0; blk < 2; ++blk) {
-            const bf16* kr = kp(p, blk);
-            const bf16x8 a0 = *(const bf16x8*)(kr), a1 = *(const bf16x8*)(kr + 32);
             f32x4 z = {0.f, 0.f, 0.f, 0.f};
-            z = MFMA16(a0, qf[0], z); z = MFMA16(a1, qf[1], z);
+            z = MFMA16(kf(p, blk, 0), qf[0], z); z = MFMA16(kf(p, blk, 1), qf[1], z);
             s[p][blk] = z;
         }
     if (LOCAL) {
@@ -516,10 +527,7 @@
 #pragma unroll
     for (int p = 0; p < 8; ++p)
 #pragma unroll
-        for (int db = 0; db < 4; ++db) {
-            const bf16x8 vf = *(const bf16x8*)(vp(p, db));
-            o[db] = MFMA16(vf, pb[p], o[db]);
-        }
+        for (int db = 0; db < 4; ++db) o[db] = MFMA16(vf(p, db), pb[p], o[db]);
 }
 __device__ __forceinline__ void attn_store(bf16* cat, int qrow, int h, int g, float l_run, const f32x4 (&o)[4]) {
     float l = l_run; l += __shfl_xor(l, 16); l += __shfl_xor(l, 32);
@@ -528,50 +536,74 @@
 #pragma unroll
     for (int db = 0; db < 4; ++db) { v2u w; w.x = pk2(o[db][0] * inv, o[db][1] * inv); w.y = pk2(o[db][2] * inv, o[db][3] * inv); *(v2u*)(op + 16 * db) = w; }
 }
-__device__ __forceinline__ void attn_ctx_wave(const bf16* qh, const bf16* kh, const bf16* vt, bf16* cat, int b, int h, int qb, int lane) {
+struct AStage { v4u k[4], v[4]; };
+__device__ __forceinline__ void attn_stage_load(AStage& st, const bf16* kg, const bf16* vg, int vstride, int tid) {
+#pragma unroll
+    for (int j = 0; j < 4; ++j) { const int idx = tid + 512 * j;
+        st.k[j] = *(const v4u*)(kg + (size_t)(idx >> 3) * 64 + (idx & 7) * 8);
+        st.v[j] = *(const v4u*)(vg + (size_t)(idx >> 5) * vstride + (idx & 31) * 8); }
+}
+__device__ __forceinline__ void attn_stage_store(LAS unsigned char* abuf, const AStage& st, int tid) {
+#pragma unroll
+    for (int j = 0; j < 4; ++j) { const int idx = tid + 512 * j;
+        const int key = idx >> 3, c8 = idx & 7, ko = key & 31, row = (key & ~31) + 16 * ((ko >> 2) & 1) + 4 * (ko >> 3) + (ko & 3);
+        *(LAS v4u*)(abuf + row * AK_PITCH + c8 * 16) = st.k[j];
+        const int d = idx >> 5, c = idx & 31;
+        *(LAS v4u*)(abuf + AV_OFF + d * AV_PITCH + c * 16) = st.v[j]; }
+}
+__device__ __forceinline__ void attn_chunk_lds(const bf16x8 (&qf)[2], const LAS unsigned char* abuf, float& m_run, float& l_run, f32x4 (&o)[4], int lane) {
     const int i = lane & 15, g = lane >> 4;
+    const LAS unsigned char* kb = abuf + i * AK_PITCH + 16 * g;
+    const LAS unsigned char* vb = abuf + AV_OFF + i * AV_PITCH + 16 * g;
+    auto kf = [&](int p, int blk, int ds) { return *(const LAS bf16x8*)(kb + (32 * p + 16 * blk) * AK_PITCH + 64 * ds); };
+    auto vf = [&](int p, int db) { return *(const LAS bf16x8*)(vb + (16 * db) * AV_PITCH + 64 * p); };
+    auto nb = [&](int, int, int, float v) { return v; };
+    attn_chunk<false>(qf, kf, vf, nb, m_run, l_run, o);
+}
+__device__ __forceinline__ void attn_ctx_task(const bf16* qh, const bf16* kh, const bf16* vt, bf16* cat, LAS unsigned char* abuf, int b, int h, int half, int tid) {
+    const int lane = tid & 63, wave = tid >> 6, i = lane & 15, g = lane >> 4, qb = half * 8 + wave;
     const size_t hb = ((size_t)(b * 16 + h)) << 8;
+    AStage st; attn_stage_load(st, kh + hb * 64, vt + (((size_t)(b * 16 + h) * 64) << 8), 256, tid);
     const bf16* qp = qh + (hb + qb * 16 + i) * 64 + 8 * g;
     bf16x8 qf[2]; qf[0] = *(const bf16x8*)qp; qf[1] = *(const bf16x8*)(qp + 32);
-    const bf16* kbase = kh + (hb + 8 * (i >> 2) + (i & 3)) * 64 + 8 * g;
-    const bf16* vbase = vt + (((size_t)(b * 16 + h) * 64 + i) << 8) + 8 * g;
+    attn_stage_store(abuf, st, tid);
+    __syncthreads();
     float m_run = -INFINITY, l_run = 0.f; f32x4 o[4];
 #pragma unroll
     for (int db = 0; db < 4; ++db) o[db] = (f32x4){0.f, 0.f, 0.f, 0.f};
-    auto kp = [&](int p, int blk) { return kbase + (32 * p + 4 * blk) * 64; };
-    auto vp = [&](int p, int db) { return vbase + (size_t)(16 * db) * 256 + 32 * p; };
-    auto nb = [&](int, int, int, float v) { return v; };
-    attn_chunk<false>(qf, kp, vp, nb, m_run, l_run, o);
+    attn_chunk_lds(qf, abuf, m_run, l_run, o, lane);
     attn_store(cat, b * 256 + qb * 16 + i, h, g, l_run, o);
 }
-__device__ __forceinline__ void attn_lat_wave(const bf16* qh, const bf16* kh, const bf16* vt, const bf16* kc, const bf16* cvt, const float* rpb_lh, bf16* cat,
-                                              int layer, int b, int h, int r, int cq, int lane) {
-    const int i = lane & 15, g = lane >> 4;
+__device__ __forceinline__ void attn_lat_task(const bf16* qh, const bf16* kh, const bf16* vt, const bf16* kc, const bf16* cvt, const float* rpb_lh, bf16* cat, LAS unsigned char* abuf,
+                                              int layer, int b, int h, int rp, int tid) {
+    const int lane = tid & 63, wave = tid >> 6, i = lane & 15, g = lane >> 4;
+    const int r = 2 * rp + (wave >> 2), cq = wave & 3;
     const int c0 = 16 * cq;
     const int cs0 = (cq == 0) ? 0 : (cq == 1) ? 8 : (cq == 2) ? 24 : 32;
     const int rs = min(max(r - 4, 0), 24);
     const size_t hb = (size_t)NCTX * 16 + (((size_t)(b * 16 + h)) << 11);
     const int tq = r * 64 + c0 + i;
+    const size_t cb = ((size_t)(b * 2 + layer) * 16 + h);
+    const bf16* ckg = kc + cb * 512 * 64; const bf16* cvg = cvt + cb * 64 * 512;
+    AStage st; attn_stage_load(st, ckg, cvg, 512, tid);
     const bf16* qp = qh + (hb + tq) * 64 + 8 * g;
     bf16x8 qf[2]; qf[0] = *(const bf16x8*)qp; qf[1] = *(const bf16x8*)(qp + 32);
     float m_run = -INFINITY, l_run = 0.f; f32x4 o[4];
 #pragma unroll
     for (int db = 0; db < 4; ++db) o[db] = (f32x4){0.f, 0.f, 0.f, 0.f};
-    auto nb = [&](int, int, int, float v) { return v; };
-    const size_t cb = ((size_t)(b * 2 + layer) * 16 + h);
-    const bf16* ckbase = kc + (cb * 512 + 8 * (i >> 2) + (i & 3)) * 64 + 8 * g;
-    const bf16* cvbase = cvt + (cb * 64 + i) * 512 + 8 * g;
-#pragma unroll 1
-    for (int ch = 0; ch < 2; ++ch) {
-        auto kp = [&](int p, int blk) { return ckbase + (256 * ch + 32 * p + 4 * blk) * 64; };
-        auto vp = [&](int p, int db) { return cvbase + (size_t)(16 * db) * 512 + 256 * ch + 32 * p; };
-        attn_chunk<false>(qf, kp, vp, nb, m_run, l_run, o);
-    }
+    attn_stage_store(abuf, st, tid);
+    __syncthreads();
+    attn_stage_load(st, ckg + 256 * 64, cvg + 256, 512, tid);
+    attn_chunk_lds(qf, abuf, m_run, l_run, o, lane);
+    __syncthreads();
+    attn_stage_store(abuf, st, tid);
+    __syncthreads();
+    attn_chunk_lds(qf, abuf, m_run, l_run, o, lane);
     {
         const bf16* kbase = kh + (hb + (size_t)rs * 64 + cs0 + 8 * (i >> 2) + (i & 3)) * 64 + 8 * g;
         const bf16* vbase = vt + (size_t)NCTX * 1024 + (((size_t)(b * 16 + h) * 64 + i) << 11) + (size_t)rs * 64 + cs0 + 8 * g;
-        auto kp = [&](int p, int blk) { return kbase + (64 * p + 4 * blk) * 64; };
-        auto vp = [&](int p, int db) { return vbase + (size_t)(16 * db) * 2048 + 64 * p; };
+        auto kf = [&](int p, int blk, int ds) { return *(const bf16x8*)(kbase + (64 * p + 4 * blk) * 64 + 32 * ds); };
+        auto vf = [&](int p, int db) { return *(const bf16x8*)(vbase + (size_t)(16 * db) * 2048 + 64 * p); };
         const int c = c0 + i;
         const int cst = min(max(c - 8, 0), 48);
         auto bf = [&](int p, int blk, int rr, float v) {
@@ -581,13 +613,15 @@
             const float bias = rpb_lh[dr * 31 + dc] * LOG2E;
             return (kcol >= cst && kcol < cst + 16) ? v + bias : -1e30f;
         };
-        attn_chunk<true>(qf, kp, vp, bf, m_run, l_run, o);
+        attn_chunk<true>(qf, kf, vf, bf, m_run, l_run, o);
     }
     attn_store(cat, NCTX + b * 2048 + tq, h, g, l_run, o);
 }
 
-struct SsmPar { float are, aim; float bbr[16], bbi[16]; bf16x8 cf[4]; };
-__device__ __forceinline__ void ssm_params(SsmPar& P, const Args& a, int layer, int dir, int g, int lane) {
+constexpr int SSM_BU_PITCH = 132;
+constexpr int SSM_WAVE_LDS = 16 * SSM_BU_PITCH * 4 + 16 * 272 + 512;
+struct SsmPar { float are, aim; bf16x8 bb[8]; bf16x8 cf[4]; };
+__device__ __forceinline__ void ssm_params(SsmPar& P, const Args& a, int layer, int dir, int g, LAS float* coefl, int lane) {
     const int ldg = (layer * 2 + dir) * 32 + g;
     const float lre = a.in[I_ARE][(size_t)ldg * 64 + lane], lim = a.in[I_AIM][(size_t)ldg * 64 + lane];
     const float dt = expf(a.in[I_LDT][ldg]);
@@ -598,16 +632,22 @@
     const float sn = sinf(ang), cs = cosf(ang);
     P.are = mag * cs; P.aim = mag * sn;
     const float xr = P.are - 1.0f, xi = P.aim, den = 1.0f / (lre * lre + lim * lim);
-    const float cr = (xr * lre + xi * lim) * den, ci = (xi * lre - xr * lim) * den;
-    const float* br = a.in[I_BRE] + ((size_t)ldg * 64 + lane) * 16; const float* bi = a.in[I_BIM] + ((size_t)ldg * 64 + lane) * 16;
-#pragma unroll
-    for (int q = 0; q < 4; ++q) {
-        const f32x4 r4 = *(const f32x4*)(br + 4 * q), i4 = *(const f32x4*)(bi + 4 * q);
-#pragma unroll
-        for (int e = 0; e < 4; ++e) { P.bbr[4 * q + e] = cr * r4[e] - ci * i4[e]; P.bbi[4 * q + e] = cr * i4[e] + ci * r4[e]; }
-    }
-    const int m = lane & 15, gq = lane >> 4;
-    const float* cre = a.in[I_CRE] + ((size_t)ldg * 16 + m) * 64; const float* cim = a.in[I_CIM] + ((size_t)ldg * 16 + m) * 64;
+    coefl[2 * lane] = (xr * lre + xi * lim) * den; coefl[2 * lane + 1] = (xi * lre - xr * lim) * den;
+    LDS_WAIT(); asm volatile("" ::: "memory");
+    const int nrow = lane & 15, gq = lane >> 4, m0 = 8 * (gq & 1);
+#pragma unroll
+    for (int blk = 0; blk < 8; ++blk) {
+        const int n = 16 * blk + nrow, p = n >> 1, comp = n & 1;
+        const float cr = coefl[2 * p], ci = coefl[2 * p + 1];
+        const float* br = a.in[I_BRE] + ((size_t)ldg * 64 + p) * 16 + m0; const float* bi = a.in[I_BIM] + ((size_t)ldg * 64 + p) * 16 + m0;
+        const f32x4 r0 = *(const f32x4*)br, r1 = *(const f32x4*)(br + 4), i0 = *(const f32x4*)bi, i1 = *(const f32x4*)(bi + 4);
+        float v[8];
+#pragma unroll
+        for (int e = 0; e < 4; ++e) { v[e] = comp ? cr * i0[e] + ci * r0[e] : cr * r0[e] - ci * i0[e]; v[4 + e] = comp ? cr * i1[e] + ci * r1[e] : cr * r1[e] - ci * i1[e]; }
+        v4u w; w.x = pk2(v[0], v[1]); w.y = pk2(v[2], v[3]); w.z = pk2(v[4], v[5]); w.w = pk2(v[6], v[7]);
+        P.bb[blk] = __builtin_bit_cast(bf16x8, w);
+    }
+    const float* cre = a.in[I_CRE] + ((size_t)ldg * 16 + nrow) * 64; const float* cim = a.in[I_CIM] + ((size_t)ldg * 16 + nrow) * 64;
 #pragma unroll
     for (int s = 0; s < 4; ++s) {
         const int p0 = 16 * s + 4 * gq;
@@ -617,52 +657,70 @@
     }
 }
 template <bool DO_Y>
-__device__ __forceinline__ void ssm_scan256(const SsmPar& P, const float* ub, float* ybuf, int row0, int dir, int g, float& hr, float& hi, LAS float* ulds, LAS unsigned* hb, int lane) {
+__device__ __forceinline__ void ssm_scan256(const SsmPar& P, const float* ub, float* ybuf, int row0, int dir, int g, float& hr, float& hi, LAS float* bul, LAS unsigned* hb, int lane) {
     const int col = lane & 15, gq = lane >> 4;
+    const float* up = ub + (size_t)(row0 + (dir ? 240 : 0) + col) * 512 + g * 16 + 8 * (gq & 1);
+    const long ustep = dir ? -16 * 512 : 16 * 512;
+    f32x4 n0 = *(const f32x4*)up, n1 = *(const f32x4*)(up + 4);
 #pragma unroll 1
-    for (int half = 0; half < 2; ++half) {
-        const int tok_lo = dir ? 128 * (1 - half) : 128 * half;
-        LDS_WAIT();
-#pragma unroll
-        for (int q = 0; q < 8; ++q) {
-            const int j = 16 * q + (lane >> 2), c4 = lane & 3;
-            const f32x4 v = *(const f32x4*)(ub + (size_t)(row0 + tok_lo + j) * 512 + g * 16 + 4 * c4);
-            *(LAS f32x4*)(ulds + j * 16 + 4 * c4) = v;
+    for (int sb = 0; sb < 16; ++sb) {
+        const int tb = dir ? 240 - 16 * sb : 16 * sb;
+        const f32x4 c0 = n0, c1 = n1;
+        if (sb < 15) { up += ustep; n0 = *(const f32x4*)up; n1 = *(const f32x4*)(up + 4); }
+        unsigned w0 = pk2(c0[0], c0[1]), w1 = pk2(c0[2], c0[3]), w2 = pk2(c1[0], c1[1]), w3 = pk2(c1[2], c1[3]);
+        if (gq >= 2) {
+            w0 = pk2(c0[0] - __uint_as_float(w0 << 16), c0[1] - __uint_as_float(w0 & 0xffff0000u));
+            w1 = pk2(c0[2] - __uint_as_float(w1 << 16), c0[3] - __uint_as_float(w1 & 0xffff0000u));
+            w2 = pk2(c1[0] - __uint_as_float(w2 << 16), c1[1] - __uint_as_float(w2 & 0xffff0000u));
+            w3 = pk2(c1[2] - __uint_as_float(w3 << 16), c1[3] - __uint_as_float(w3 & 0xffff0000u));
+        }
+        const bf16x8 uf = __builtin_bit_cast(bf16x8, (v4u){w0, w1, w2, w3});
+#pragma unroll
+        for (int blk = 0; blk < 8; ++blk) {
+            f32x4 d = {0.f, 0.f, 0.f, 0.f};
+            d = MFMA16(P.bb[blk], uf, d);
+            *(LAS f32x4*)(bul + col * SSM_BU_PITCH + 16 * blk + 4 * gq) = d;
         }
         LDS_WAIT(); asm volatile("" ::: "memory");
-#pragma unroll 1
-        for (int sb = 0; sb < 8; ++sb) {
-#pragma unroll
-            for (int i = 0; i < 16; ++i) {
-                const int j = dir ? 127 - (16 * sb + i) : 16 * sb + i;
-                const LAS f32x4* up = (const LAS f32x4*)(ulds + j * 16);
-                const f32x4 u0 = up[0], u1 = up[1], u2 = up[2], u3 = up[3];
-                float br0 = P.bbr[0] * u0[0], bi0 = P.bbi[0] * u0[0], br1 = P.bbr[1] * u0[1], bi1 = P.bbi[1] * u0[1];
-                br0 = fmaf(P.bbr[2], u0[2], br0); bi0 = fmaf(P.bbi[2], u0[2], bi0); br1 = fmaf(P.bbr[3], u0[3], br1); bi1 = fmaf(P.bbi[3], u0[3], bi1);
-                br0 = fmaf(P.bbr[4], u1[0], br0); bi0 = fmaf(P.bbi[4], u1[0], bi0); br1 = fmaf(P.bbr[5], u1[1], br1); bi1 = fmaf(P.bbi[5], u1[1], bi1);
-                br0 = fmaf(P.bbr[6], u1[2], br0); bi0 = fmaf(P.bbi[6], u1[2], bi0); br1 = fmaf(P.bbr[7], u1[3], br1); bi1 = fmaf(P.bbi[7], u1[3], bi1);
-                br0 = fmaf(P.bbr[8], u2[0], br0); bi0 = fmaf(P.bbi[8], u2[0], bi0); br1 = fmaf(P.bbr[9], u2[1], br1); bi1 = fmaf(P.bbi[9], u2[1], bi1);
-                br0 = fmaf(P.bbr[10], u2[2], br0); bi0 = fmaf(P.bbi[10], u2[2], bi0); br1 = fmaf(P.bbr[11], u2[3], br1); bi1 = fmaf(P.bbi[11], u2[3], bi1);
-                br0 = fmaf(P.bbr[12], u3[0], br0); bi0 = fmaf(P.bbi[12], u3[0], bi0); br1 = fmaf(P.bbr[13], u3[1], br1); bi1 = fmaf(P.bbi[13], u3[1], bi1);
-                br0 = fmaf(P.bbr[14], u3[2], br0); bi0 = fmaf(P.bbi[14], u3[2], bi0); br1 = fmaf(P.bbr[15], u3[3], br1); bi1 = fmaf(P.bbi[15], u3[3], bi1);
-                const float nr = fmaf(P.are, hr, fmaf(-P.aim, hi, br0 + br1));
-                const float ni = fmaf(P.are, hi, fmaf(P.aim, hr, bi0 + bi1));
-                hr = nr; hi = ni;
-                if (DO_Y) hb[(j & 15) * 68 + lane] = pk2(hr, hi);
+        f32x2 bu[16];
+#pragma unroll
+        for (int i = 0; i < 16; ++i) { const int ti = dir ? 15 - i : i; bu[i] = *(const LAS f32x2*)(bul + ti * SSM_BU_PITCH + 2 * lane); }
+#pragma unroll
+        for (int i = 0; i < 16; ++i) {
+            const int ti = dir ? 15 - i : i;
+            const float nr = fmaf(P.are, hr, fmaf(-P.aim, hi, bu[i][0]));
+            const float ni = fmaf(P.are, hi, fmaf(P.aim, hr, bu[i][1]));
+            hr = nr; hi = ni;
+            if (DO_Y) hb[ti * 68 + lane] = pk2(hr, hi);
+        }
+        if (DO_Y) {
+            LDS_WAIT(); asm volatile("" ::: "memory");
+            f32x4 y = {0.f, 0.f, 0.f, 0.f};
+#pragma unroll
+            for (int s = 0; s < 4; ++s) {
+                const bf16x8 bfr = *(const LAS bf16x8*)((const LAS unsigned char*)hb + col * 272 + (32 * s + 8 * gq) * 2);
+                y = MFMA16(P.cf[s], bfr, y);
             }
-            if (DO_Y) {
-                LDS_WAIT(); asm volatile("" ::: "memory");
-                f32x4 y = {0.f, 0.f, 0.f, 0.f};
-#pragma unroll
-                for (int s = 0; s < 4; ++s) {
-                    const bf16x8 bfr = *(const LAS bf16x8*)((const LAS unsigned char*)hb + col * 272 + (32 * s + 8 * gq) * 2);
-                    y = MFMA16(P.cf[s], bfr, y);
-                }
-                const int jb = dir ? 127 - (16 * sb + 15) : 16 * sb;
-                *(f32x4*)(ybuf + (size_t)(row0 + tok_lo + jb + col) * 512 + g * 16 + 4 * gq) = y;
-                LDS_WAIT(); asm volatile("" ::: "memory");
-            }
-        }
+            *(f32x4*)(ybuf + (size_t)(row0 + tb + col) * 512 + g * 16 + 4 * gq) = y;
+        }
+        LDS_WAIT(); asm volatile("" ::: "memory");
+    }
+}
+template <int W>
+__device__ __forceinline__ void pool_task(const float* PB, bf16* CAT, int row0, int seq0, int n, int ch) {
+    float v[47];
+    const int t0 = row0 - seq0;
+#pragma unroll
+    for (int i = 0; i < 47; ++i) { const int t = t0 - 8 + i; v[i] = (t >= 0 && t < n) ? PB[(size_t)(seq0 + t) * 512 + ch] : 0.f; }
+#pragma unroll
+    for (int i = 0; i < 32; ++i) {
+        const int t = t0 + i;
+        const int lo = max(t - W / 2, 0), hi2 = min(t - W / 2 + W, n);
+        float s = 0.f;
+#pragma unroll
+        for (int j = 0; j < W; ++j) s += v[i + 8 - W / 2 + j];
+        const float o = s / (float)(hi2 - lo) - v[i + 8];
+        CAT[(size_t)(row0 + i) * D + 1536 + ch] = (bf16)f2bf(o);
     }
 }
 
@@ -683,11 +741,11 @@
     for (int ph = args.ph_lo; ph < args.ph_hi; ++ph) {
         const int layer = ph < 3 ? 0 : (ph - 3) / 9;
         const int kind = ph < 3 ? ph : 3 + (ph - 3) % 9;
-        int tid = threadIdx.x; asm volatile("" : "+v"(tid));
-        const int lane = tid & 63, wave = __builtin_amdgcn_readfirstlane(tid >> 6);
-        int bx = blockIdx.x; asm volatile("" : "+s"(bx));
-        const int vcu = (G % 8 == 0) ? (bx % 8) * (G / 8) + bx / 8 : bx;
-        const int gw = vcu * 8 + wave, NGW = G * 8;
+#define PHASE_IDS int tid = threadIdx.x; asm volatile("" : "+v"(tid)); const int lane = tid & 63, wave = __builtin_amdgcn_readfirstlane(tid >> 6); \
+        int bx = blockIdx.x; asm volatile("" : "+s"(bx)); const int vcu = (G % 8 == 0) ? (bx % 8) * (G / 8) + bx / 8 : bx; const int gw = vcu * 8 + wave, NGW = G * 8; (void)lane; (void)gw; (void)NGW;
+        const int nrep = (((REPMASK) >> kind) & 1) && (REPLAYER < 0 || REPLAYER == layer) ? 2 : 1;
+#pragma unroll 1
+        for (int rep = 0; rep < nrep; ++rep) {
         size_t opq = 0; asm volatile("" : "+s"(opq));
         unsigned char* ws = args.ws + opq;
         float* modp = (float*)(ws + WS_MODP); float* modf = (float*)(ws + WS_MODF);
@@ -702,7 +760,7 @@
         bf16* WGLU = (bf16*)(ws + WS_WGLU) + (size_t)layer * 1024 * 512;
         const float* modl = modf + (size_t)layer * 3 * (6 * D);
 
-        if (PHON(0) && kind == 0) {
+        if (PHON(0) && kind == 0) { PHASE_IDS
             LAS float* scr = (LAS float*)(lds + wave * 16640);
             constexpr int N_MODP = 2 * 16 * 48;
             constexpr int T_IN = 32 * 56, T_OUT = 32 * 32, T_FI = 32 * 176, T_FO = 88 * 32, T_GLU = 8 * 16, T_L = T_IN + T_OUT + T_FI + T_FO + T_GLU;
@@ -740,7 +798,7 @@
                     dst[2048] = (bf16)f2bf(a1[0]); dst[2560] = (bf16)f2bf(a1[1]); dst[3072] = (bf16)f2bf(a1[2]); dst[3584] = (bf16)f2bf(a1[3]);
                 }
             }
-        } else if (PHON(1) && kind == 1) {
+        } else if (PHON(1) && kind == 1) { PHASE_IDS
             for (int e = bx * 512 + tid; e < 2 * 3 * 6 * D; e += G * 512) {
                 const int l = e / (3 * 6 * D), rj = e % (3 * 6 * D), rr = rj / (6 * D), j = rj % (6 * D);
                 float s = args.in[I_BMOD][(size_t)l * 6 * D + j];
@@ -748,7 +806,7 @@
                 for (int kc = 0; kc < 16; ++kc) s += modp[((size_t)(l * 16 + kc) * 3 + rr) * (6 * D) + j];
                 modf[e] = s;
             }
-        } else if (PHON(2) && (kind == 2 || kind == 8 || kind == 11)) {
+        } else if (PHON(2) && (kind == 2 || kind == 8 || kind == 11)) { PHASE_IDS
             const bool fin = (kind == 11 && layer == DEPTH - 1);
             const int nl = (kind == 11) ? layer + 1 : layer;
             const int which = (kind == 8) ? 3 : 0;
@@ -761,25 +819,38 @@
                     norm_row(xr, gain, mrow + which * D, mrow + (which + 1) * D, Hb + (size_t)row * D, nullptr, lane);
                 }
             }
-        } else if (PHON(3) && kind == 3) {
+        } else if (PHON(3) && kind == 3) { PHASE_IDS
             pg8::Gemm g{Hb, WIN, MTOK, INW, D}; pg8::StaticOrder S; S.init(MTOK, INW, G, bx);
             EpiIn E{QH, KH, VT, UB, PB, args.out + OUT_CK, args.out + OUT_CV, layer};
             pg8::gemm_phase<EpiIn, pg8::StaticOrder, true, true>(lds, g, S, E, tid);
-        } else if (PHON(4) && kind == 4) {
-            constexpr int T_SL = 128, T_AL = 512, T_SC = 256, T_AC = 1024, T_PL = 384, T_ALL = T_SL + T_AL + T_SC + T_AC + T_PL;
-            LAS float* ulds = (LAS float*)(lds + wave * 8192);
-            LAS unsigned* hbuf = (LAS unsigned*)(lds + 65536 + wave * 4352);
-            LAS float* Fl = (LAS float*)(lds + 65536 + 8 * 4352);
-            for (int task = bx; task < T_ALL; task += G) {
-                int r = task;
+        } else if (PHON(4) && kind == 4) { PHASE_IDS
+            constexpr int T_AL = 512, T_SL = 128, T_AC = 1024, T_SC = 256, T_PL = 384, T_ALL = T_AL + T_SL + T_AC + T_SC + T_PL;
+            LAS unsigned char* abuf = lds;
+            LAS float* bul = (LAS float*)(lds + wave * SSM_WAVE_LDS);
+            LAS unsigned* hbuf = (LAS unsigned*)(lds + wave * SSM_WAVE_LDS + 16 * SSM_BU_PITCH * 4);
+            LAS float* coefl = (LAS float*)(lds + wave * SSM_WAVE_LDS + 16 * SSM_BU_PITCH * 4 + 16 * 272);
+            LAS float* Fl = (LAS float*)(lds + 8 * SSM_WAVE_LDS);
+            volatile LAS int* slot = (volatile LAS int*)(lds + 8 * SSM_WAVE_LDS + 4096);
+            unsigned* qctr = (unsigned*)(ws + WS_CTL) + CW_TASK + 64 * (layer * 2 + rep);
+            if (tid == 0) slot[0] = (int)__hip_atomic_fetch_add(qctr, 1u, __ATOMIC_RELAXED, __HIP_MEMORY_SCOPE_AGENT);
+            __syncthreads();
+            int cur = __builtin_amdgcn_readfirstlane(slot[0]); int par = 1;
+            while (cur < T_ALL) {
+                if (tid == 0) slot[par] = (int)__hip_atomic_fetch_add(qctr, 1u, __ATOMIC_RELAXED, __HIP_MEMORY_SCOPE_AGENT);
+                int r = cur;
                 int tl = lane; asm volatile("" : "+v"(tl));
                 const int tidl = wave * 64 + tl;
-                if (r < T_SL) {
+                const int mm = rep ? MIXMASK : 31;
+                if (r < T_AL) {
+                    if (mm & 2) { const int b = r >> 8, h = (r >> 4) & 15, rp = r & 15;
+                        attn_lat_task(QH, KH, VT, kcb, cvt, args.in[I_RPB] + ((size_t)layer * 16 + h) * 15 * 31, CAT, abuf, layer, b, h, rp, tidl); }
+                } else if ((r -= T_AL) < T_SL) {
+                    if (mm & 1) {
                     const int b = r >> 6, g = (r >> 1) & 31, dir = r & 1, c = wave;
-                    SsmPar P; ssm_params(P, args, layer, dir, g, tl);
+                    SsmPar P; ssm_params(P, args, layer, dir, g, coefl, tl);
                     const int row0 = NCTX + b * 2048 + 256 * c;
                     float hr = 0.f, hi = 0.f;
-                    ssm_scan256<false>(P, UB, nullptr, row0, dir, g, hr, hi, ulds, hbuf, tl);
+                    ssm_scan256<false>(P, UB, nullptr, row0, dir, g, hr, hi, bul, hbuf, tl);
                     Fl[(c * 64 + tl) * 2] = hr; Fl[(c * 64 + tl) * 2 + 1] = hi;
                     __syncthreads();
                     float pr = P.are, pi = P.aim;
@@ -789,48 +860,36 @@
                     hr = st[0]; hi = st[1];
                     if (dir == 0) { for (int cc = 0; cc < c; ++cc) { const float fr_ = Fl[(cc * 64 + tl) * 2], fi_ = Fl[(cc * 64 + tl) * 2 + 1]; const float nr = pr * hr - pi * hi + fr_, ni = pr * hi + pi * hr + fi_; hr = nr; hi = ni; } }
                     else { for (int cc = 7; cc > c; --cc) { const float fr_ = Fl[(cc * 64 + tl) * 2], fi_ = Fl[(cc * 64 + tl) * 2 + 1]; const float nr = pr * hr - pi * hi + fr_, ni = pr * hi + pi * hr + fi_; hr = nr; hi = ni; } }
-                    ssm_scan256<true>(P, UB, dir ? YB : YF, row0, dir, g, hr, hi, ulds, hbuf, tl);
-                    __syncthreads();
-                    continue;
-                }
-                r -= T_SL;
-                if (r < T_AL) {
-                    const int b = r >> 8, h = (r >> 4) & 15, rp = r & 15;
-                    attn_lat_wave(QH, KH, VT, kcb, cvt, args.in[I_RPB] + ((size_t)layer * 16 + h) * 15 * 31, CAT, layer, b, h, 2 * rp + (wave >> 2), wave & 3, tl);
-                    continue;
-                }
-                r -= T_AL;
-                if (r < T_SC) {
+                    ssm_scan256<true>(P, UB, dir ? YB : YF, row0, dir, g, hr, hi, bul, hbuf, tl);
+                    }
+                } else if ((r -= T_SL) < T_AC) {
+                    if (mm & 8) { const int b = r >> 5, h = (r >> 1) & 15, half = r & 1; attn_ctx_task(QH, KH, VT, CAT, abuf, b, h, half, tidl); }
+                } else if ((r -= T_AC) < T_SC) {
+                    if (mm & 4) {
                     const int item = r * 8 + wave; const int b = item >> 6, g = (item >> 1) & 31, dir = item & 1;
-                    SsmPar P; ssm_params(P, args, layer, dir, g, tl);
+                    SsmPar P; ssm_params(P, args, layer, dir, g, coefl, tl);
                     float hr = 0.f, hi = 0.f;
-                    ssm_scan256<true>(P, UB, dir ? YB : YF, b * 256, dir, g, hr, hi, ulds, hbuf, tl);
+                    ssm_scan256<true>(P, UB, dir ? YB : YF, b * 256, dir, g, hr, hi, bul, hbuf, tl);
                     float* so = args.out + OUT_ST + ((((size_t)(b * 2 + layer) * 2 + dir) * 32 + g) * 64 + tl) * 2;
                     *(f32x2*)so = (f32x2){hr, hi};
-                    continue;
-                }
-                r -= T_SC;
-                if (r < T_AC) {
-                    const int b = r >> 5, h = (r >> 1) & 15, half = r & 1;
-                    attn_ctx_wave(QH, KH, VT, CAT, b, h, half * 8 + wave, tl);
-                    continue;
-                }
-                r -= T_AC;
-                {
-                    const int row0 = r * 32; const int ch = tidl; const int win = 2 << (ch >> 7);
+                    }
+                } else {
+                    r -= T_SC;
+                    if (mm & 16) {
+                    const int row0 = r * 32; const int ch = tidl;
                     const int seq0 = row0 < NCTX ? (row0 & ~255) : NCTX + ((row0 - NCTX) & ~2047);
                     const int n = row0 < NCTX ? 256 : 2048;
-                    for (int i = 0; i < 32; ++i) {
-                        const int t = row0 + i - seq0;
-                        const int lo = max(t - win / 2, 0), hi2 = min(t - win / 2 + win, n);
-                        float s = 0.f;
-                        for (int q = lo; q < hi2; ++q) s += PB[(size_t)(seq0 + q) * 512 + ch];
-                        const float v = s / (float)(hi2 - lo) - PB[(size_t)(row0 + i) * 512 + ch];
-                        CAT[(size_t)(row0 + i) * D + 1536 + ch] = (bf16)f2bf(v);
+                    const int grp = __builtin_amdgcn_readfirstlane(ch >> 7);
+                    if (grp == 0) pool_task<2>(PB, CAT, row0, seq0, n, ch);
+                    else if (grp == 1) pool_task<4>(PB, CAT, row0, seq0, n, ch);
+                    else if (grp == 2) pool_task<8>(PB, CAT, row0, seq0, n, ch);
+                    else pool_task<16>(PB, CAT, row0, seq0, n, ch);
                     }
                 }
+                __syncthreads();
+                cur = __builtin_amdgcn_readfirstlane(slot[par]); par ^= 1;
             }
-        } else if (PHON(5) && kind == 5) {
+        } else if (PHON(5) && kind == 5) { PHASE_IDS
             const float* dsk = args.in[I_SD] + (size_t)layer * 512;
             for (size_t e4 = (size_t)bx * 512 + tid; e4 < (size_t)MTOK * 128; e4 += (size_t)G * 512) {
                 const int c4 = (int)(e4 & 127) * 4;
@@ -841,24 +900,25 @@
                 v2u w; w.x = pk2(o[0], o[1]); w.y = pk2(o[2], o[3]);
                 *(v2u*)(YA + e4 * 4) = w;
             }
-        } else if (PHON(6) && kind == 6) {
+        } else if (PHON(6) && kind == 6) { PHASE_IDS
             pg8::Gemm g{YA, WGLU, MTOK, 1024, 512}; pg8::StaticOrder S; S.init(MTOK, 1024, G, bx);
             EpiGlu E{CAT, args.in[I_BGLU] + (size_t)layer * 1024};
             pg8::gemm_phase<EpiGlu, pg8::StaticOrder, true, true>(lds, g, S, E, tid);
-        } else if (PHON(7) && kind == 7) {
+        } else if (PHON(7) && kind == 7) { PHASE_IDS
             pg8::Gemm g{CAT, WOUT, MTOK, D, D}; pg8::StaticOrder S; S.init(MTOK, D, G, bx);
             EpiRes E{layer == 0 ? args.in[I_XP] : XA, layer == 0 ? args.in[I_XS] : XA + (size_t)NCTX * D, XA, modl + 2 * D};
             pg8::gemm_phase<EpiRes, pg8::StaticOrder, true, true>(lds, g, S, E, tid);
-        } else if (PHON(9) && kind == 9) {
+        } else if (PHON(9) && kind == 9) { PHASE_IDS
             pg8::Gemm g{Hb, WFI, MTOK, 2 * FFH, D}; pg8::StaticOrder S; S.init(MTOK, 2 * FFH, G, bx);
             EpiSwi E{HID};
             pg8::gemm_phase<EpiSwi, pg8::StaticOrder, true, true>(lds, g, S, E, tid);
-        } else if (PHON(10) && kind == 10) {
+        } else if (PHON(10) && kind == 10) { PHASE_IDS
             pg8::Gemm g{HID, WFO, MTOK, D, FFH}; pg8::StaticOrder S; S.init(MTOK, D, G, bx);
             EpiRes E{XA, XA + (size_t)NCTX * D, XA, modl + 5 * D};
             pg8::gemm_phase<EpiRes, pg8::StaticOrder, true, true>(lds, g, S, E, tid);
         }
-        if (ph + 1 < args.ph_hi) xcd_barrier(bar);
+        if (ph + 1 < args.ph_hi || rep + 1 < nrep) xcd_barrier(bar);
+        }
     }
 }
 
```

After: 3.136 ms. -12.4%, faster.
